# Performance work log

Hardware: AMD Instinct MI355X
Metric: run time of the kernel (lower is better)

## Reference

```python
"""Hybrid decoder trunk: DEPTH layers, each with parallel head groups.

Per layer (sandwich RMSNorm around every sub-layer, post-norm output added to residual):
  1. macaron half-step SwiGLU FFN (residual weight 1/2)
  2. token mixing: one combined input projection whose columns are partitioned among
     three head groups that all read the same normalised input:
       A  stick-breaking attention (4 heads x 64, no positional encoding, strictly causal)
       B  multi-head latent attention (8 heads, low-rank q / kv latents, decoupled rotary key)
       C  short gated convolution (256 channels, y = B * conv3(C * h), causal depthwise)
     group outputs are concatenated (256 + 512 + 256 = D_MODEL) into one output projection
  3. macaron half-step SwiGLU FFN (residual weight 1/2)
  4. per-layer input embedding: p[i] projected to D_MODEL, sigmoid-gated by the residual

Inputs: x (BATCH, SEQ, D_MODEL) f32, p (DEPTH, BATCH, SEQ, 256) f32,
        positions (BATCH, SEQ) int32, per-layer weights stacked on a leading DEPTH axis.
Output: (BATCH, SEQ, D_MODEL).
"""
import jax, jax.numpy as jnp
from jax import lax
import numpy as np

D_MODEL = 1024
BATCH = 8
SEQ = 2048
DEPTH = 2

PLE_DIM = 256
HEAD_DIM = 64
SB_WIDTH = D_MODEL // 4
SB_HEADS = SB_WIDTH // HEAD_DIM
MLA_WIDTH = D_MODEL // 2
MLA_HEADS = MLA_WIDTH // HEAD_DIM
MLA_NOPE_DIM = 64
MLA_ROPE_DIM = 32
MLA_V_DIM = HEAD_DIM
MLA_Q_RANK = 384
MLA_KV_RANK = 256
CONV_WIDTH = D_MODEL // 4
CONV_K = 3
MIX_WIDTH = SB_WIDTH + MLA_WIDTH + CONV_WIDTH
IN_SIZES = (SB_WIDTH, SB_WIDTH, SB_WIDTH,
            MLA_Q_RANK, MLA_KV_RANK, MLA_ROPE_DIM,
            CONV_WIDTH, CONV_WIDTH, CONV_WIDTH)
IN_WIDTH = sum(IN_SIZES)
D_FF = 2816
Q_BLOCK = 128
ROPE_BASE = 10000.0
EPS = 1e-6
NEG_INF = -1e30


def rmsnorm(x, g):
    xf = x.astype(jnp.float32)
    y = xf * lax.rsqrt(jnp.mean(xf * xf, axis=-1, keepdims=True) + EPS)
    return (y * g.astype(jnp.float32)).astype(x.dtype)


def swiglu(x, w_gate, w_up, w_down):
    return (jax.nn.silu(x @ w_gate) * (x @ w_up)) @ w_down


def rope(x, pos):
    half = x.shape[-1] // 2
    inv = ROPE_BASE ** (-jnp.arange(half, dtype=jnp.float32) / half)
    ang = pos.astype(jnp.float32)[..., None] * inv
    cos = jnp.cos(ang)[:, :, None, :]
    sin = jnp.sin(ang)[:, :, None, :]
    xf = x.astype(jnp.float32)
    x1, x2 = xf[..., :half], xf[..., half:]
    return jnp.concatenate([x1 * cos - x2 * sin, x2 * cos + x1 * sin], axis=-1).astype(x.dtype)


def stick_breaking_attention(q, k, v):
    S = q.shape[1]
    scale = q.shape[-1] ** -0.5
    outs = []
    for start in range(0, S, Q_BLOCK):
        end = start + Q_BLOCK
        z = jnp.einsum("bqhd,bkhd->bhqk", q[:, start:end], k[:, :end],
                       preferred_element_type=jnp.float32) * scale
        t_idx = start + jnp.arange(Q_BLOCK)[:, None]
        s_idx = jnp.arange(end)[None, :]
        mask = s_idx < t_idx
        log_not = jnp.where(mask, -jax.nn.softplus(z), 0.0)
        after = lax.cumsum(log_not, axis=3, reverse=True) - log_not
        w = jnp.where(mask, jnp.exp(jax.nn.log_sigmoid(z) + after), 0.0)
        outs.append(jnp.einsum("bhqk,bkhd->bqhd", w.astype(v.dtype), v[:, :end]))
    return jnp.concatenate(outs, axis=1)


def latent_attention(c_q, c_kv, k_rope_raw, pos, g_q, g_kv, w_uq, w_ukv):
    B, S = c_q.shape[0], c_q.shape[1]
    q = (rmsnorm(c_q, g_q) @ w_uq).reshape(B, S, MLA_HEADS, MLA_NOPE_DIM + MLA_ROPE_DIM)
    q_nope, q_rope = q[..., :MLA_NOPE_DIM], rope(q[..., MLA_NOPE_DIM:], pos)
    kv = (rmsnorm(c_kv, g_kv) @ w_ukv).reshape(B, S, MLA_HEADS, MLA_NOPE_DIM + MLA_V_DIM)
    k_nope, v = kv[..., :MLA_NOPE_DIM], kv[..., MLA_NOPE_DIM:]
    k_rope = rope(k_rope_raw[:, :, None, :], pos)[:, :, 0, :]
    scale = (MLA_NOPE_DIM + MLA_ROPE_DIM) ** -0.5
    outs = []
    for start in range(0, S, Q_BLOCK):
        end = start + Q_BLOCK
        sc = (jnp.einsum("bqhd,bkhd->bhqk", q_nope[:, start:end], k_nope[:, :end],
                         preferred_element_type=jnp.float32)
              + jnp.einsum("bqhr,bkr->bhqk", q_rope[:, start:end], k_rope[:, :end],
                           preferred_element_type=jnp.float32)) * scale
        mask = jnp.arange(end)[None, :] <= (start + jnp.arange(Q_BLOCK)[:, None])
        w = jax.nn.softmax(jnp.where(mask, sc, NEG_INF), axis=-1)
        outs.append(jnp.einsum("bhqk,bkhd->bqhd", w.astype(v.dtype), v[:, :end]))
    return jnp.concatenate(outs, axis=1)


def short_gated_conv(b_gate, c_gate, h, w_conv):
    u = c_gate * h
    y = lax.conv_general_dilated(u, w_conv[:, None, :].astype(u.dtype), window_strides=(1,),
                                 padding=[(CONV_K - 1, 0)],
                                 dimension_numbers=("NWC", "WIO", "NWC"),
                                 feature_group_count=u.shape[-1])
    return b_gate * y


def setup_inputs(seed: int = 0) -> dict:
    key = jax.random.key(seed)
    ks = iter(jax.random.split(key, 32))

    def dense(shape, fan_in):
        return jax.random.normal(next(ks), shape, jnp.float32) * fan_in ** -0.5

    def gain(dim):
        return 1.0 + 0.05 * jax.random.normal(next(ks), (DEPTH, dim), jnp.float32)

    x = jax.random.normal(next(ks), (BATCH, SEQ, D_MODEL), jnp.float32)
    p = jax.random.normal(next(ks), (DEPTH, BATCH, SEQ, PLE_DIM), jnp.float32)
    offsets = jax.random.randint(next(ks), (BATCH, 1), 0, 1024, dtype=jnp.int32)
    positions = offsets + jnp.arange(SEQ, dtype=jnp.int32)[None, :]
    return {
        "x": x, "p": p, "positions": positions,
        "g_ffn1_pre": gain(D_MODEL),
        "w1_gate": dense((DEPTH, D_MODEL, D_FF), D_MODEL),
        "w1_up": dense((DEPTH, D_MODEL, D_FF), D_MODEL),
        "w1_down": dense((DEPTH, D_FF, D_MODEL), D_FF),
        "g_ffn1_post": gain(D_MODEL),
        "g_mix_pre": gain(D_MODEL),
        "w_in": dense((DEPTH, D_MODEL, IN_WIDTH), D_MODEL),
        "g_mla_q": gain(MLA_Q_RANK),
        "w_mla_uq": dense((DEPTH, MLA_Q_RANK, MLA_HEADS * (MLA_NOPE_DIM + MLA_ROPE_DIM)), MLA_Q_RANK),
        "g_mla_kv": gain(MLA_KV_RANK),
        "w_mla_ukv": dense((DEPTH, MLA_KV_RANK, MLA_HEADS * (MLA_NOPE_DIM + MLA_V_DIM)), MLA_KV_RANK),
        "w_conv": dense((DEPTH, CONV_K, CONV_WIDTH), CONV_K),
        "w_out": dense((DEPTH, MIX_WIDTH, D_MODEL), MIX_WIDTH),
        "g_mix_post": gain(D_MODEL),
        "g_ffn2_pre": gain(D_MODEL),
        "w2_gate": dense((DEPTH, D_MODEL, D_FF), D_MODEL),
        "w2_up": dense((DEPTH, D_MODEL, D_FF), D_MODEL),
        "w2_down": dense((DEPTH, D_FF, D_MODEL), D_FF),
        "g_ffn2_post": gain(D_MODEL),
        "g_ple_pre": gain(D_MODEL),
        "w_ple_gate": dense((DEPTH, D_MODEL, D_MODEL), D_MODEL),
        "w_ple_proj": dense((DEPTH, PLE_DIM, D_MODEL), PLE_DIM),
        "g_ple_post": gain(D_MODEL),
    }


def reference(x, p, positions, g_ffn1_pre, w1_gate, w1_up, w1_down, g_ffn1_post,
              g_mix_pre, w_in, g_mla_q, w_mla_uq, g_mla_kv, w_mla_ukv, w_conv, w_out,
              g_mix_post, g_ffn2_pre, w2_gate, w2_up, w2_down, g_ffn2_post,
              g_ple_pre, w_ple_gate, w_ple_proj, g_ple_post):
    B, S = x.shape[0], x.shape[1]
    split_at = [int(i) for i in np.cumsum(IN_SIZES)[:-1]]
    for i in range(DEPTH):
        h = rmsnorm(x, g_ffn1_pre[i])
        x = x + 0.5 * rmsnorm(swiglu(h, w1_gate[i], w1_up[i], w1_down[i]), g_ffn1_post[i])

        h = rmsnorm(x, g_mix_pre[i])
        (sb_q, sb_k, sb_v, c_q, c_kv, k_rope_raw,
         cv_b, cv_c, cv_h) = jnp.split(h @ w_in[i], split_at, axis=-1)
        heads = lambda t: t.reshape(B, S, SB_HEADS, HEAD_DIM)
        y_sb = stick_breaking_attention(heads(sb_q), heads(sb_k), heads(sb_v))
        y_mla = latent_attention(c_q, c_kv, k_rope_raw, positions, g_mla_q[i], g_mla_kv[i],
                                 w_mla_uq[i], w_mla_ukv[i])
        y_cv = short_gated_conv(cv_b, cv_c, cv_h, w_conv[i])
        mixed = jnp.concatenate([y_sb.reshape(B, S, SB_WIDTH),
                                 y_mla.reshape(B, S, MLA_WIDTH), y_cv], axis=-1) @ w_out[i]
        x = x + rmsnorm(mixed, g_mix_post[i])

        h = rmsnorm(x, g_ffn2_pre[i])
        x = x + 0.5 * rmsnorm(swiglu(h, w2_gate[i], w2_up[i], w2_down[i]), g_ffn2_post[i])

        h = rmsnorm(x, g_ple_pre[i])
        e = jax.nn.sigmoid(h @ w_ple_gate[i]) * (p[i].astype(x.dtype) @ w_ple_proj[i])
        x = x + rmsnorm(e, g_ple_post[i])
    return x
```

## Files before the change

### kernel.hip

```cpp
#include <hip/hip_runtime.h>
#include <cstdio>
#include <cstdint>
#include <cmath>

typedef unsigned short bf16;
typedef short bf16x8 __attribute__((ext_vector_type(8)));
typedef float f32x4 __attribute__((ext_vector_type(4)));
typedef unsigned u32x4 __attribute__((ext_vector_type(4)));
typedef unsigned u32x2 __attribute__((ext_vector_type(2)));

constexpr int BATCH = 8, SEQ = 2048, T = BATCH * SEQ, D = 1024, FF = 2816, DEPTH = 2;
constexpr int NGU = 2 * FF;
constexpr int NIN = 2304;
constexpr int IN_SBQ = 0, IN_SBK = 256, IN_SBV = 512, IN_CQ = 768, IN_KR = 1152, IN_CKV = 1280, IN_CVB = 1536, IN_CVC = 1792, IN_CVH = 2048;
constexpr int QRANK = 384, KVRANK = 256, NQ = 768, NKV = 1024, PLE = 256;
constexpr float EPS = 1e-6f;

constexpr size_t MiB = 1u << 20;
constexpr size_t WS_CTL = 0;
constexpr size_t WS_SSQ = 1 * MiB;
constexpr size_t WS_SSKV = WS_SSQ + 2 * T * 4;
constexpr size_t WS_ROPE = 2 * MiB;
constexpr size_t WS_W = 4 * MiB;
constexpr size_t WO_GU1 = 0, WO_D1 = WO_GU1 + (size_t)NGU * D, WO_GU2 = WO_D1 + (size_t)D * FF, WO_D2 = WO_GU2 + (size_t)NGU * D,
                 WO_IN = WO_D2 + (size_t)D * FF, WO_UQ = WO_IN + (size_t)NIN * D, WO_UKV = WO_UQ + (size_t)NQ * QRANK,
                 WO_OUT = WO_UKV + (size_t)NKV * KVRANK, WO_PG = WO_OUT + (size_t)D * D, WO_PP = WO_PG + (size_t)D * D,
                 W_LAYER = WO_PP + (size_t)D * PLE;
constexpr size_t WS_HM = 92 * MiB;
constexpr size_t WS_KR = 124 * MiB;
constexpr size_t WS_REG = 125 * MiB;
constexpr size_t WS_IN = WS_REG, WS_QM = WS_REG + 72 * MiB, WS_KV = WS_REG + 96 * MiB;
constexpr size_t WS_HID = WS_REG, WS_Y = WS_REG + 88 * MiB, WS_P16 = WS_REG + 120 * MiB;
constexpr size_t WS_PP = WS_REG;
constexpr size_t WS_END = WS_REG + 128 * MiB;
static_assert(WS_W + 2 * W_LAYER * 2 <= WS_HM, "weights fit");

__device__ __forceinline__ unsigned f2bf(float f) { unsigned u = __float_as_uint(f); return (u + 0x7fffu + ((u >> 16) & 1u)) >> 16; }
__device__ __forceinline__ unsigned pk2(float lo, float hi) { return f2bf(lo) | (f2bf(hi) << 16); }
__device__ __forceinline__ float bf2f(unsigned short b) { return __uint_as_float((unsigned)b << 16); }
__device__ __forceinline__ float wave_sum(float v) {
#pragma unroll
    for (int o = 1; o < 64; o <<= 1) v += __shfl_xor(v, o);
    return v;
}

enum { MAP_ID = 0, MAP_GATE, MAP_UP, MAP_IN, MAP_UQ, MAP_UKV };
__device__ __forceinline__ int dmap(int kind, int c) {
    switch (kind) {
        case MAP_GATE: return 256 * (c >> 7) + (c & 127);
        case MAP_UP:   return 256 * (c >> 7) + 128 + (c & 127);
        case MAP_IN:   return c < 1152 ? c : (c < 1408 ? IN_CKV + (c - 1152) : (c < 1440 ? IN_KR + (c - 1408) : IN_CVB + (c - 1440)));
        case MAP_UQ:   { const int h = c / 96, d = c % 96; return d < 64 ? 64 * h + d : (d < 80 ? 512 + 16 * h + (d - 64) : 640 + 16 * h + (d - 80)); }
        case MAP_UKV:  { const int h = c >> 7, d = c & 127; return d < 64 ? 64 * h + d : 512 + 64 * h + (d - 64); }
        default: return c;
    }
}
__device__ __forceinline__ void prep_item(const float* W, int K, int Nsrc, bf16* WT, int kind, const float* gain, float* scr, int item, int lane) {
    const int nblk = Nsrc / 32, kb = item / nblk, nb = item % nblk, k0 = 64 * kb, n0 = 32 * nb;
#pragma unroll 8
    for (int i = 0; i < 32; ++i) { const int kk = 2 * i + (lane >> 5); float v = W[(size_t)(k0 + kk) * Nsrc + n0 + (lane & 31)]; if (gain) v *= gain[k0 + kk]; scr[kk * 33 + (lane & 31)] = v; }
    __builtin_amdgcn_s_waitcnt(0xc07f); __builtin_amdgcn_wave_barrier();
    const int c = lane & 7;
#pragma unroll
    for (int j = 0; j < 4; ++j) { const int n = (lane >> 3) + 8 * j; const float* s = scr + (8 * c) * 33 + n;
        u32x4 o; o.x = pk2(s[0 * 33], s[1 * 33]); o.y = pk2(s[2 * 33], s[3 * 33]); o.z = pk2(s[4 * 33], s[5 * 33]); o.w = pk2(s[6 * 33], s[7 * 33]);
        *(u32x4*)(WT + (size_t)dmap(kind, n0 + n) * K + k0 + 8 * c) = o; }
    __builtin_amdgcn_s_waitcnt(0xc07f); __builtin_amdgcn_wave_barrier();
}

struct Ptrs {
    const float* x; const float* p; const int* pos;
    const float *g_ffn1_pre, *w1_gate, *w1_up, *w1_down, *g_ffn1_post, *g_mix_pre, *w_in, *g_mla_q, *w_mla_uq, *g_mla_kv, *w_mla_ukv, *w_conv, *w_out,
                *g_mix_post, *g_ffn2_pre, *w2_gate, *w2_up, *w2_down, *g_ffn2_post, *g_ple_pre, *w_ple_gate, *w_ple_proj, *g_ple_post;
    float* out; unsigned char* ws;
};

__device__ __forceinline__ void norm_row_first(const float* xrow, float* Xrow, bf16* hrow, const float* g, int lane) {
    f32x4 v[4]; float s = 0.f;
#pragma unroll
    for (int j = 0; j < 4; ++j) { v[j] = *(const f32x4*)(xrow + 4 * lane + 256 * j); s += (v[j].x * v[j].x + v[j].y * v[j].y) + (v[j].z * v[j].z + v[j].w * v[j].w); }
    const float r = 1.0f / sqrtf(wave_sum(s) * (1.f / D) + EPS);
#pragma unroll
    for (int j = 0; j < 4; ++j) { *(f32x4*)(Xrow + 4 * lane + 256 * j) = v[j]; const f32x4 gg = *(const f32x4*)(g + 4 * lane + 256 * j);
        u32x2 o; o.x = pk2(v[j].x * r * gg.x, v[j].y * r * gg.y); o.y = pk2(v[j].z * r * gg.z, v[j].w * r * gg.w); *(u32x2*)(hrow + 4 * lane + 256 * j) = o; }
}
__device__ __forceinline__ void norm_row_step(const bf16* yrow, float* Xrow, bf16* hrow, float w, const float* g_post, const float* g_next, int lane) {
    f32x4 y[4], x[4]; float s = 0.f;
#pragma unroll
    for (int j = 0; j < 4; ++j) { const u32x2 u = *(const u32x2*)(yrow + 4 * lane + 256 * j);
        y[j].x = __uint_as_float(u.x << 16); y[j].y = __uint_as_float(u.x & 0xffff0000u); y[j].z = __uint_as_float(u.y << 16); y[j].w = __uint_as_float(u.y & 0xffff0000u);
        s += (y[j].x * y[j].x + y[j].y * y[j].y) + (y[j].z * y[j].z + y[j].w * y[j].w); }
    const float r = w / sqrtf(wave_sum(s) * (1.f / D) + EPS); float s2 = 0.f;
#pragma unroll
    for (int j = 0; j < 4; ++j) { const f32x4 gg = *(const f32x4*)(g_post + 4 * lane + 256 * j); x[j] = *(const f32x4*)(Xrow + 4 * lane + 256 * j);
        x[j].x += y[j].x * r * gg.x; x[j].y += y[j].y * r * gg.y; x[j].z += y[j].z * r * gg.z; x[j].w += y[j].w * r * gg.w;
        *(f32x4*)(Xrow + 4 * lane + 256 * j) = x[j]; s2 += (x[j].x * x[j].x + x[j].y * x[j].y) + (x[j].z * x[j].z + x[j].w * x[j].w); }
    if (g_next) { const float r2 = 1.0f / sqrtf(wave_sum(s2) * (1.f / D) + EPS);
#pragma unroll
        for (int j = 0; j < 4; ++j) { const f32x4 gg = *(const f32x4*)(g_next + 4 * lane + 256 * j);
            u32x2 o; o.x = pk2(x[j].x * r2 * gg.x, x[j].y * r2 * gg.y); o.y = pk2(x[j].z * r2 * gg.z, x[j].w * r2 * gg.w); *(u32x2*)(hrow + 4 * lane + 256 * j) = o; } }
}

namespace pg8 {
#define PG8_LAS __attribute__((address_space(3)))
typedef unsigned short bf16_t;
typedef short bf16x8 __attribute__((ext_vector_type(8)));
typedef float f32x4 __attribute__((ext_vector_type(4)));
typedef unsigned u32x4 __attribute__((ext_vector_type(4)));
constexpr int BM = 256, BK = 64, HALF = 128, HTB = HALF * BK * 2  , STAGE_BYTES = 8 * HTB, NXCD = 8, WGM = 8;

__host__ __device__ __forceinline__ int lds_byte(int r, int c) { const int st = (r >> 4) * 2 + (c >> 5), rr = r & 15, cc = c & 31, ob = rr * 64 + cc * 2; return st * 1024 + (ob ^ (((ob >> 9) & 1) << 5)); }
__host__ __device__ __forceinline__ void stage_rc(int b, int& R, int& C) { const int st = b / 1024, sb = b % 1024, swz = sb ^ (((sb >> 9) & 1) << 5); R = (st >> 1) * 16 + swz / 64; C = (st & 1) * 32 + (swz % 64) / 2; }
__host__ __device__ __forceinline__ int perm32(int rho) { const int n = rho >> 4, i = rho & 15; return 8 * (i >> 2) + 4 * n + (i & 3); }

struct Unit { int pm, pn; };
struct Gemm { const bf16_t* A; const bf16_t* Bt; int M, N, K, lda, ldb, pad; };

struct StaticOrder {
    int nM, nN, nwg, G, c;
    __host__ __device__ void init(int M, int N, int G_, int c_) { nM = M / BM; nN = N / BM; nwg = nM * nN; G = G_; c = c_; }
    __host__ __device__ bool next(int i, Unit& u) const {
        const long L = (long)i * G + c; if (L >= nwg) return false;
        int wgid = (int)L; { const int q = nwg / NXCD, r = nwg % NXCD, xcd = wgid % NXCD, off = wgid / NXCD; wgid = (xcd < r ? xcd * (q + 1) : r * (q + 1) + (xcd - r) * q) + off; }
        const int nig = WGM * nN, gid = wgid / nig, fm = gid * WGM, gsz = (nM - fm) < WGM ? (nM - fm) : WGM;
        u.pm = fm + ((wgid % nig) % gsz); u.pn = (wgid % nig) / gsz; return true;
    }
    __device__ __forceinline__ void a_ready(const Unit&) const {}
    __device__ __forceinline__ void done(const Unit&) const {}
};


template <class Epi, class Sched, bool ALIGN_EPI = false, bool SP2 = false>
__device__ __forceinline__ void gemm_phase(PG8_LAS unsigned char* lds, const Gemm g, const Sched& S, const Epi& E) {
    const int tid = threadIdx.x, wid = __builtin_amdgcn_readfirstlane(tid >> 6), lane = tid & 63, wr = wid >> 2, wc = wid & 3, fr = lane & 15, fq = lane >> 4;
    const int K = g.K, nt = K / BK;
    unsigned voffA[2], voffB[2];
#pragma unroll
    for (int i = 0; i < 2; ++i) { int R, C; stage_rc(tid * 16 + i * 8192, R, C); const int Rb = Epi::PERM ? ((R & ~31) + perm32(R & 31)) : R;
        voffA[i] = (unsigned)(R * g.lda + C) * 2u; voffB[i] = (unsigned)(Rb * g.ldb + C) * 2u; }
    const size_t kstep = (size_t)(BK * 2);
    const size_t hstepA = (size_t)HALF * g.lda * 2, hstepB = (size_t)HALF * g.ldb * 2;
    const size_t tstepA = 2 * hstepA, tstepB = 2 * hstepB;
    const unsigned ldsw = (unsigned)wid * 1024u;
    const int aoff = lds_byte(wr * 64 + fr, fq * 8), boff = lds_byte(wc * 32 + fr, fq * 8);
#define PG8_SA(b, h) (((b) * 2 + (h)) * HTB)
#define PG8_SB(b, h) ((4 + (b) * 2 + (h)) * HTB)
#define PG8_STAGE(bufoff, gbase, voff) do { _Pragma("unroll") for (int _i = 0; _i < 2; ++_i) \
        __builtin_amdgcn_global_load_lds((const unsigned*)((const char*)(gbase) + (voff)[_i]), (PG8_LAS unsigned*)(lds + (bufoff) + ldsw + _i * 8192), 16, 0, 0); } while (0)
#define PG8_LDA(dst, b, h) do { _Pragma("unroll") for (int m = 0; m < 4; ++m) _Pragma("unroll") for (int k = 0; k < 2; ++k) dst[m][k] = *(const PG8_LAS bf16x8*)(lds + PG8_SA(b, h) + aoff + m * 2048 + k * 1024); } while (0)
#define PG8_LDB(dst, b, h) do { _Pragma("unroll") for (int n = 0; n < 2; ++n) _Pragma("unroll") for (int k = 0; k < 2; ++k) dst[n][k] = *(const PG8_LAS bf16x8*)(lds + PG8_SB(b, h) + boff + n * 2048 + k * 1024); } while (0)
#define PG8_MMA(ai, bj, At, Bt) do { __builtin_amdgcn_s_setprio(1); _Pragma("unroll") for (int m = 0; m < 4; ++m) _Pragma("unroll") for (int n = 0; n < 2; ++n) _Pragma("unroll") for (int k = 0; k < 2; ++k) \
        acc[ai][bj][m][n] = __builtin_amdgcn_mfma_f32_16x16x32_bf16(Bt[n][k], At[m][k], acc[ai][bj][m][n], 0, 0, 0); __builtin_amdgcn_s_setprio(0); } while (0)
#define PG8_WAIT_V(n) asm volatile("s_waitcnt vmcnt(" #n ")" ::: "memory")
#define PG8_WAIT_L(n) asm volatile("s_waitcnt lgkmcnt(" #n ")" ::: "memory")
#define PG8_BAR __builtin_amdgcn_s_barrier()
#define PG8_SCHED __builtin_amdgcn_sched_barrier(0)
    Unit cur, nxt; int ui = 0;
    if (!S.next(0, cur)) return;
    f32x4 acc[2][2][4][2];
#pragma unroll
    for (int a = 0; a < 2; ++a)
#pragma unroll
        for (int b = 0; b < 2; ++b)
#pragma unroll
            for (int m = 0; m < 4; ++m)
#pragma unroll
                for (int n = 0; n < 2; ++n) acc[a][b][m][n] = (f32x4){0.f, 0.f, 0.f, 0.f};
    bf16x8 At[4][2], B0[2][2], B1[2][2];
    const char* cA = (const char*)g.A + (size_t)cur.pm * tstepA; const char* cB = (const char*)g.Bt + (size_t)cur.pn * tstepB;
    S.a_ready(cur);
    if constexpr (SP2) {
        PG8_STAGE(PG8_SB(0, 0), cB, voffB); PG8_STAGE(PG8_SB(0, 1), cB + hstepB, voffB); PG8_STAGE(PG8_SA(0, 0), cA, voffA); PG8_STAGE(PG8_SA(0, 1), cA + hstepA, voffA);
        if (wr == 1) PG8_BAR;
        PG8_WAIT_V(2); PG8_BAR;
        PG8_STAGE(PG8_SB(1, 0), cB + kstep, voffB); PG8_STAGE(PG8_SA(1, 0), cA + kstep, voffA); PG8_STAGE(PG8_SB(1, 1), cB + hstepB + kstep, voffB);
        PG8_WAIT_V(6); PG8_BAR;
    } else {
        PG8_STAGE(PG8_SB(0, 0), cB, voffB); PG8_STAGE(PG8_SA(0, 0), cA, voffA); PG8_STAGE(PG8_SB(0, 1), cB + hstepB, voffB); PG8_STAGE(PG8_SA(0, 1), cA + hstepA, voffA);
        if (wr == 1) PG8_BAR;
        PG8_WAIT_V(4); PG8_BAR;
        PG8_STAGE(PG8_SB(1, 0), cB + kstep, voffB); PG8_STAGE(PG8_SA(1, 0), cA + kstep, voffA); PG8_STAGE(PG8_SB(1, 1), cB + hstepB + kstep, voffB);
        PG8_WAIT_V(6); PG8_BAR;
    }
    for (;;) {
        const bool has_next = S.next(ui + 1, nxt);
        const char* nA = has_next ? (const char*)g.A + (size_t)nxt.pm * tstepA : cA; const char* nB = has_next ? (const char*)g.Bt + (size_t)nxt.pn * tstepB : cB;
        for (int t = 0; t < nt; t += 2) {
            const bool last = (t == nt - 2);
            const char* a1 = cA + (size_t)(t + 1) * kstep;
            const char* a2 = last ? nA : cA + (size_t)(t + 2) * kstep; const char* b2 = last ? nB : cB + (size_t)(t + 2) * kstep;
            const char* a3 = a2 + kstep; const char* b3 = b2 + kstep;
            if (last && has_next) S.a_ready(nxt);
            if constexpr (SP2) {
            PG8_LDB(B0, 0, 0); PG8_LDB(B1, 0, 1); PG8_SCHED; PG8_LDA(At, 0, 0); PG8_STAGE(PG8_SA(1, 1), a1 + hstepA, voffA);
            PG8_WAIT_V(8); PG8_WAIT_L(0); PG8_BAR; PG8_MMA(0, 0, At, B0); PG8_MMA(0, 1, At, B1); PG8_BAR; PG8_SCHED;
            PG8_LDA(At, 0, 1); PG8_STAGE(PG8_SB(0, 0), b2, voffB); PG8_STAGE(PG8_SB(0, 1), b2 + hstepB, voffB); PG8_STAGE(PG8_SA(0, 0), a2, voffA);
            PG8_WAIT_V(8); PG8_WAIT_L(0); PG8_BAR; PG8_MMA(1, 0, At, B0); PG8_MMA(1, 1, At, B1); PG8_BAR; PG8_SCHED;
            PG8_LDB(B0, 1, 0); PG8_LDB(B1, 1, 1); PG8_SCHED; PG8_LDA(At, 1, 0); PG8_STAGE(PG8_SA(0, 1), a2 + hstepA, voffA);
            PG8_WAIT_V(8); PG8_WAIT_L(0); PG8_BAR; PG8_MMA(0, 0, At, B0); PG8_MMA(0, 1, At, B1); PG8_BAR; PG8_SCHED;
            PG8_LDA(At, 1, 1); PG8_STAGE(PG8_SB(1, 0), b3, voffB); PG8_STAGE(PG8_SB(1, 1), b3 + hstepB, voffB); PG8_STAGE(PG8_SA(1, 0), a3, voffA);
            PG8_WAIT_V(8); PG8_WAIT_L(0); PG8_BAR; PG8_MMA(1, 0, At, B0); PG8_MMA(1, 1, At, B1); PG8_BAR; PG8_SCHED;
            } else {
            PG8_LDB(B0, 0, 0); PG8_SCHED; PG8_LDA(At, 0, 0); PG8_STAGE(PG8_SA(1, 1), a1 + hstepA, voffA);
            PG8_WAIT_L(8); PG8_BAR; PG8_WAIT_L(0); PG8_MMA(0, 0, At, B0); PG8_BAR; PG8_SCHED;
            PG8_LDB(B1, 0, 1); PG8_STAGE(PG8_SB(0, 0), b2, voffB);
            PG8_BAR; PG8_WAIT_L(0); PG8_MMA(0, 1, At, B1); PG8_BAR;
            PG8_LDA(At, 0, 1); PG8_STAGE(PG8_SA(0, 0), a2, voffA);
            PG8_BAR; PG8_WAIT_L(0); PG8_MMA(1, 0, At, B0); PG8_BAR; PG8_SCHED;
            PG8_STAGE(PG8_SB(0, 1), b2 + hstepB, voffB);
            PG8_WAIT_V(6); PG8_BAR; PG8_MMA(1, 1, At, B1); PG8_BAR;
            PG8_LDB(B0, 1, 0); PG8_SCHED; PG8_LDA(At, 1, 0); PG8_STAGE(PG8_SA(0, 1), a2 + hstepA, voffA);
            PG8_WAIT_L(8); PG8_BAR; PG8_WAIT_L(0); PG8_MMA(0, 0, At, B0); PG8_BAR; PG8_SCHED;
            PG8_LDB(B1, 1, 1); PG8_STAGE(PG8_SB(1, 0), b3, voffB);
            PG8_BAR; PG8_WAIT_L(0); PG8_MMA(0, 1, At, B1); PG8_BAR;
            PG8_LDA(At, 1, 1); PG8_STAGE(PG8_SA(1, 0), a3, voffA);
            PG8_BAR; PG8_WAIT_L(0); PG8_MMA(1, 0, At, B0); PG8_BAR; PG8_SCHED;
            PG8_STAGE(PG8_SB(1, 1), b3 + hstepB, voffB);
            PG8_WAIT_V(6); PG8_BAR; PG8_MMA(1, 1, At, B1); PG8_BAR;
            }
        }
        if constexpr (ALIGN_EPI) { if (wr == 0) PG8_BAR; }
        if constexpr (!Epi::AFTER_DRAIN) { E(acc, cur, wr, wc, fr, fq); S.done(cur); }
        if (!has_next) break;
#pragma unroll
        for (int a = 0; a < 2; ++a)
#pragma unroll
            for (int b = 0; b < 2; ++b)
#pragma unroll
                for (int m = 0; m < 4; ++m)
#pragma unroll
                    for (int n = 0; n < 2; ++n) acc[a][b][m][n] = (f32x4){0.f, 0.f, 0.f, 0.f};
        cur = nxt; cA = nA; cB = nB; ++ui;
        if constexpr (ALIGN_EPI) { if (wr == 1) PG8_BAR; }
    }
    PG8_WAIT_V(0);
    if constexpr (!ALIGN_EPI) { if (wr == 0) PG8_BAR; }
    PG8_BAR;
    if constexpr (Epi::AFTER_DRAIN) { E.fused(acc, cur, wr, wc, fr, fq, lds, wid, lane); S.done(cur); }
#undef PG8_SA
#undef PG8_SB
#undef PG8_STAGE
#undef PG8_LDA
#undef PG8_LDB
#undef PG8_MMA
#undef PG8_WAIT_V
#undef PG8_WAIT_L
#undef PG8_BAR
#undef PG8_SCHED
}
}

namespace pg8 {
__device__ __forceinline__ unsigned cvt_pk_bf16(float lo, float hi) { unsigned r; asm volatile("v_cvt_pk_bf16_f32 %0, %1, %2" : "=v"(r) : "v"(lo), "v"(hi)); return r; }
__device__ __forceinline__ float silu_f(float x) { return x * __builtin_amdgcn_rcpf(1.f + __builtin_amdgcn_exp2f(-1.4426950408889634f * x)); }
__device__ __forceinline__ float sigmoid_f(float x) { return __builtin_amdgcn_rcpf(1.f + __builtin_amdgcn_exp2f(-1.4426950408889634f * x)); }
__device__ __forceinline__ u32x4 pack8(const f32x4& a, const f32x4& b) { u32x4 w; w.x = cvt_pk_bf16(a[0], a[1]); w.y = cvt_pk_bf16(a[2], a[3]); w.z = cvt_pk_bf16(b[0], b[1]); w.w = cvt_pk_bf16(b[2], b[3]); return w; }
struct EpiGU {
    static constexpr bool PERM = true, AFTER_DRAIN = false;
    bf16_t* H; int ldh, pad;
    __device__ __forceinline__ void operator()(const f32x4 (&acc)[2][2][4][2], const Unit& u, int wr, int wc, int fr, int fq) const {
        const int row0 = u.pm * BM + wr * 64 + fr, col0 = u.pn * HALF + wc * 32 + 8 * fq;
#pragma unroll
        for (int ai = 0; ai < 2; ++ai)
#pragma unroll
            for (int m = 0; m < 4; ++m) { bf16_t* rowp = H + (size_t)(row0 + ai * HALF + m * 16) * ldh + col0;
                f32x4 h0, h1;
#pragma unroll
                for (int j = 0; j < 4; ++j) { h0[j] = silu_f(acc[ai][0][m][0][j]) * acc[ai][1][m][0][j]; h1[j] = silu_f(acc[ai][0][m][1][j]) * acc[ai][1][m][1][j]; }
                *(u32x4*)rowp = pack8(h0, h1); }
    }
};
template <int KIND> struct EpiStore {
    static constexpr bool PERM = true, AFTER_DRAIN = false;
    bf16_t* O; float* ssq; float* sskv; const float* ss; const float* rt; int ldc; float ssdim;
    __device__ __forceinline__ void operator()(const f32x4 (&acc)[2][2][4][2], const Unit& u, int wr, int wc, int fr, int fq) const {
        const int row0 = u.pm * BM + wr * 64 + fr, col0 = u.pn * BM + wc * 32 + 8 * fq;
#pragma unroll
        for (int ai = 0; ai < 2; ++ai)
#pragma unroll
            for (int m = 0; m < 4; ++m) { const int row = row0 + ai * HALF + m * 16; bf16_t* rowp = O + (size_t)row * ldc + col0;
                f32x4 v[2][2];
#pragma unroll
                for (int bj = 0; bj < 2; ++bj) { v[bj][0] = acc[ai][bj][m][0]; v[bj][1] = acc[ai][bj][m][1]; }
                if (KIND == 2 || KIND == 3) { const float sc = 1.0f / sqrtf(ss[row] / ssdim + 1e-6f);
#pragma unroll
                    for (int bj = 0; bj < 2; ++bj) { v[bj][0] = v[bj][0] * sc; v[bj][1] = v[bj][1] * sc; } }
                if (KIND == 2) { if (u.pn == 2) {
#pragma unroll
                    for (int n = 0; n < 2; ++n) { const f32x4 cs = *(const f32x4*)(rt + (size_t)row * 32 + 8 * (fq & 1) + 4 * n), sn = *(const f32x4*)(rt + (size_t)row * 32 + 16 + 8 * (fq & 1) + 4 * n);
                        const f32x4 x1 = v[0][n], x2 = v[1][n]; v[0][n] = x1 * cs - x2 * sn; v[1][n] = x2 * cs + x1 * sn; } } }
                if (KIND == 1) { if (u.pn >= 3 && u.pn <= 5) { float part = 0.f;
#pragma unroll
                    for (int bj = 0; bj < 2; ++bj) if (bj == 0 || u.pn != 4)
#pragma unroll
                        for (int n = 0; n < 2; ++n) { const f32x4 x = v[bj][n]; part += (x[0] * x[0] + x[1] * x[1]) + (x[2] * x[2] + x[3] * x[3]); }
                    part += __shfl_xor(part, 16); part += __shfl_xor(part, 32);
                    if (fq == 0) atomicAdd((u.pn == 5 ? sskv : ssq) + row, part); } }
#pragma unroll
                for (int bj = 0; bj < 2; ++bj) *(u32x4*)(rowp + bj * HALF) = pack8(v[bj][0], v[bj][1]); }
    }
};
template <bool FIRST> struct EpiPle {
    static constexpr bool PERM = true, AFTER_DRAIN = false;
    float* PP; bf16_t* E; int ldc, pad;
    __device__ __forceinline__ void operator()(const f32x4 (&acc)[2][2][4][2], const Unit& u, int wr, int wc, int fr, int fq) const {
        const int row0 = u.pm * BM + wr * 64 + fr, col0 = u.pn * BM + wc * 32 + 8 * fq;
#pragma unroll
        for (int ai = 0; ai < 2; ++ai)
#pragma unroll
            for (int m = 0; m < 4; ++m) { const size_t off = (size_t)(row0 + ai * HALF + m * 16) * ldc + col0;
#pragma unroll
                for (int bj = 0; bj < 2; ++bj) {
                    if (FIRST) { *(f32x4*)(PP + off + bj * HALF) = acc[ai][bj][m][0]; *(f32x4*)(PP + off + bj * HALF + 4) = acc[ai][bj][m][1]; }
                    else { const f32x4 p0 = *(const f32x4*)(PP + off + bj * HALF), p1 = *(const f32x4*)(PP + off + bj * HALF + 4); f32x4 e0, e1;
#pragma unroll
                        for (int j = 0; j < 4; ++j) { e0[j] = sigmoid_f(acc[ai][bj][m][0][j]) * p0[j]; e1[j] = sigmoid_f(acc[ai][bj][m][1][j]) * p1[j]; }
                        *(u32x4*)(E + off + bj * HALF) = pack8(e0, e1); } } }
    }
};
}
constexpr int GEMM_LDS = 131072;
template <class Epi> __global__ void __launch_bounds__(512, 2) k_pg8(pg8::Gemm g, Epi e) {
    extern __shared__ __attribute__((aligned(16))) unsigned char lds[];
    pg8::StaticOrder S; S.init(g.M, g.N, (int)gridDim.x, (int)blockIdx.x);
    pg8::gemm_phase<Epi, pg8::StaticOrder, true, true>((PG8_LAS unsigned char*)lds, g, S, e);
}
template <class Epi> static void pgemm(hipStream_t st, const bf16* A, int lda, const bf16* Bt, int ldb, int N, int K, const Epi& e) {
    static bool once = false;
    if (!once) { once = true; if (hipFuncSetAttribute((const void*)k_pg8<Epi>, hipFuncAttributeMaxDynamicSharedMemorySize, GEMM_LDS) != hipSuccess) fprintf(stderr, "hipFuncSetAttribute failed\n"); }
    pg8::Gemm g{A, Bt, T, N, K, lda, ldb, 0};
    hipLaunchKernelGGL(k_pg8<Epi>, dim3(256), dim3(512), GEMM_LDS, st, g, e);
}


namespace att {
#define ATT_LAS __attribute__((address_space(3)))
typedef float f32x16 __attribute__((ext_vector_type(16)));
typedef short s16x4 __attribute__((ext_vector_type(4)));
typedef float f32x2_t __attribute__((ext_vector_type(2)));
typedef __bf16 bf16x2_t __attribute__((ext_vector_type(2)));
__device__ __forceinline__ unsigned cvtpk(float lo, float hi) { f32x2_t v = {lo, hi}; bf16x2_t b = __builtin_convertvector(v, bf16x2_t); return __builtin_bit_cast(unsigned, b); }
__device__ __forceinline__ int rho(int kp) { const int h = kp >> 4, r = kp & 15; return (r & 3) + 8 * (r >> 2) + 4 * h; }
__device__ __forceinline__ float swap_other(float v) { auto rr = __builtin_amdgcn_permlane32_swap(__float_as_uint(v), __float_as_uint(v), false, false);
    return (threadIdx.x & 32) ? __uint_as_float(rr[0]) : __uint_as_float(rr[1]); }
struct AttnP { const bf16* IN; const bf16* QM; const bf16* KV; const bf16* KR; bf16* HM; };
constexpr int VSTR = 192;
constexpr int ATT_LDS = 2 * 64 * (208 + VSTR) + 64;
constexpr float L2E = 1.4426950408889634f;

template <bool SB> __device__ __forceinline__ void attn_unit(ATT_LAS unsigned char* lds, const AttnP& P, int b, int h, int qb) {
    constexpr int DKS = SB ? 4 : 6, KSTR = SB ? 144 : 208, KBUF = 64 * KSTR, VBUF = 64 * VSTR, BUF = KBUF + VBUF;
    const int tid = threadIdx.x, lane = tid & 63, wid = __builtin_amdgcn_readfirstlane(tid >> 6), r32 = lane & 31, hh = lane >> 5;
    const size_t row0 = (size_t)b * SEQ;
    const int R0 = qb * 256, qrow = R0 + 32 * wid + r32;
    ATT_LAS int* flags = (ATT_LAS int*)(lds + 2 * 64 * (208 + VSTR));
    bf16x8 qf[DKS];
    if (SB) { const bf16* q = P.IN + (row0 + qrow) * NIN + IN_SBQ + 64 * h;
#pragma unroll
        for (int ks = 0; ks < 4; ++ks) qf[ks] = *(const bf16x8*)(q + 16 * ks + 8 * hh); }
    else { const bf16* q = P.QM + (row0 + qrow) * NQ;
#pragma unroll
        for (int ks = 0; ks < 4; ++ks) qf[ks] = *(const bf16x8*)(q + 64 * h + 16 * ks + 8 * hh);
        qf[DKS - 2] = *(const bf16x8*)(q + 512 + 16 * h + 8 * hh); qf[DKS - 1] = *(const bf16x8*)(q + 640 + 16 * h + 8 * hh); }
    const int skey = tid >> 3, sch = tid & 7, srow = 32 * (skey >> 5) + rho(skey & 31);
    const int rkey = (tid >> 2) & 63, rrow = 32 * (rkey >> 5) + rho(rkey & 31);
    const bf16* kg = SB ? P.IN + (row0 + skey) * NIN + IN_SBK + 64 * h + 8 * sch : P.KV + (row0 + skey) * NKV + 64 * h + 8 * sch;
    const bf16* vg = SB ? P.IN + (row0 + skey) * NIN + IN_SBV + 64 * h + 8 * sch : P.KV + (row0 + skey) * NKV + 512 + 64 * h + 8 * sch;
    const bf16* rg = P.KR + (row0 + rkey) * 32 + 8 * (tid & 3);
    const size_t kvpitch = SB ? NIN : NKV;
    const int kdst = srow * KSTR + 16 * sch, vdst = KBUF + srow * VSTR + 16 * sch, rdst = rrow * KSTR + 128 + 16 * (tid & 3);
    const int jhi = 4 * qb + 3, ntiles = jhi + 1, jw = 4 * qb + (wid >> 1);
    const int kfr = r32 * KSTR + 16 * hh;
    const int vfr = KBUF + (4 * hh + ((lane & 15) >> 2)) * VSTR + (16 * ((lane >> 4) & 1) + 4 * (lane & 3)) * 2;
    f32x16 o0 = {}, o1 = {};
    float carry = 0.f;
    float lsum = 0.f;
    if (!SB) carry = -1e30f;
    constexpr float CS = SB ? 0.125f * L2E : 0.10206207261596575f * L2E;
    u32x4 kreg, vreg, rreg = {};
#define ATT_TILE(i) (SB ? (jhi - (i)) : (i))
#define ATT_LOAD(j) do { kreg = *(const u32x4*)(kg + (size_t)(j) * 64 * kvpitch); vreg = *(const u32x4*)(vg + (size_t)(j) * 64 * kvpitch); if (!SB && tid < 256) rreg = *(const u32x4*)(rg + (size_t)(j) * 64 * 32); } while (0)
#define ATT_WRITE(st) do { *(ATT_LAS u32x4*)(lds + (st) * BUF + kdst) = kreg; *(ATT_LAS u32x4*)(lds + (st) * BUF + vdst) = vreg; if (!SB && tid < 256) *(ATT_LAS u32x4*)(lds + (st) * BUF + rdst) = rreg; } while (0)
    ATT_LOAD(ATT_TILE(0)); ATT_WRITE(0);
    __syncthreads();
    bool wdone = false;
    for (int i = 0; i < ntiles; ++i) {
        const int j = ATT_TILE(i), st = i & 1;
        if (i + 1 < ntiles) ATT_LOAD(ATT_TILE(i + 1));
        if (j <= jw && !wdone) {
            ATT_LAS unsigned char* kb = lds + st * BUF;
            f32x16 s0 = {}, s1 = {};
#pragma unroll
            for (int ks = 0; ks < DKS; ++ks) {
                const bf16x8 k0 = *(const ATT_LAS bf16x8*)(kb + kfr + 32 * ks), k1 = *(const ATT_LAS bf16x8*)(kb + kfr + 32 * KSTR + 32 * ks);
                s0 = __builtin_amdgcn_mfma_f32_32x32x16_bf16(k0, qf[ks], s0, 0, 0, 0); s1 = __builtin_amdgcn_mfma_f32_32x32x16_bf16(k1, qf[ks], s1, 0, 0, 0); }
            const int key0 = 64 * j + 16 * hh;
            unsigned pw[2][8];
            if (SB) {
                const bool msk = (64 * j + 63 >= R0 + 32 * wid);
                float run1 = 0.f, run0 = 0.f;
#pragma unroll
                for (int r = 15; r >= 0; --r) { const float zl = fminf(s1[r] * CS, 126.f); float sp = __builtin_amdgcn_logf(1.f + __builtin_amdgcn_exp2f(zl)); float ls = zl - sp + run1;
                    if (msk && (key0 + 32 + r >= qrow)) { sp = 0.f; ls = -1e30f; } s1[r] = ls; run1 -= sp; }
#pragma unroll
                for (int r = 15; r >= 0; --r) { const float zl = fminf(s0[r] * CS, 126.f); float sp = __builtin_amdgcn_logf(1.f + __builtin_amdgcn_exp2f(zl)); float ls = zl - sp + run0;
                    if (msk && (key0 + r >= qrow)) { sp = 0.f; ls = -1e30f; } s0[r] = ls; run0 -= sp; }
                const float oth1 = swap_other(run1), oth0 = swap_other(run0);
                const float base1 = carry + (hh == 0 ? oth1 : 0.f);
                const float base0 = carry + run1 + oth1 + (hh == 0 ? oth0 : 0.f);
                carry += (run1 + oth1) + (run0 + oth0);
#pragma unroll
                for (int r = 0; r < 16; ++r) { s1[r] = __builtin_amdgcn_exp2f(s1[r] + base1); s0[r] = __builtin_amdgcn_exp2f(s0[r] + base0); }
            } else {
                const bool msk = (64 * j + 63 > R0 + 32 * wid);
                if (msk) {
#pragma unroll
                    for (int r = 0; r < 16; ++r) { if (key0 + r > qrow) s0[r] = -1e30f; if (key0 + 32 + r > qrow) s1[r] = -1e30f; } }
                float mx = fmaxf(s0[0], s1[0]);
#pragma unroll
                for (int r = 1; r < 16; ++r) mx = fmaxf(mx, fmaxf(s0[r], s1[r]));
                mx = fmaxf(mx, swap_other(mx));
                const float mn = fmaxf(carry, mx), alpha = __builtin_amdgcn_exp2f((carry - mn) * CS), mc = mn * CS; carry = mn;
                float ps = 0.f;
#pragma unroll
                for (int r = 0; r < 16; ++r) { s0[r] = __builtin_amdgcn_exp2f(s0[r] * CS - mc); s1[r] = __builtin_amdgcn_exp2f(s1[r] * CS - mc); ps += s0[r] + s1[r]; }
                lsum = lsum * alpha + ps;
#pragma unroll
                for (int r = 0; r < 16; ++r) { o0[r] *= alpha; o1[r] *= alpha; }
            }
#pragma unroll
            for (int t = 0; t < 8; ++t) { pw[0][t] = cvtpk(s0[2 * t], s0[2 * t + 1]); pw[1][t] = cvtpk(s1[2 * t], s1[2 * t + 1]); }
#pragma unroll
            for (int blk = 0; blk < 2; ++blk)
#pragma unroll
                for (int sx = 0; sx < 2; ++sx) {
                    const u32x4 pfu = {pw[blk][4 * sx], pw[blk][4 * sx + 1], pw[blk][4 * sx + 2], pw[blk][4 * sx + 3]}; const bf16x8 pf = __builtin_bit_cast(bf16x8, pfu);
#pragma unroll
                    for (int dblk = 0; dblk < 2; ++dblk) {
                        ATT_LAS unsigned char* vp = kb + vfr + (32 * blk + 16 * sx) * VSTR + 64 * dblk;
                        const s16x4 lo = __builtin_bit_cast(s16x4, __builtin_amdgcn_ds_read_tr16_b64_v4i16((ATT_LAS s16x4*)vp));
                        const s16x4 hi = __builtin_bit_cast(s16x4, __builtin_amdgcn_ds_read_tr16_b64_v4i16((ATT_LAS s16x4*)(vp + 8 * VSTR)));
                        const bf16x8 vf = {lo[0], lo[1], lo[2], lo[3], hi[0], hi[1], hi[2], hi[3]};
                        if (dblk == 0) o0 = __builtin_amdgcn_mfma_f32_32x32x16_bf16(vf, pf, o0, 0, 0, 0); else o1 = __builtin_amdgcn_mfma_f32_32x32x16_bf16(vf, pf, o1, 0, 0, 0);
                    }
                }
            if (SB) wdone = __all(carry < -160.f) != 0;
        }
        if (i + 1 < ntiles) ATT_WRITE(st ^ 1);
        if (SB) { if (lane == 0) flags[st * 8 + wid] = wdone ? 1 : 0; }
        __syncthreads();
        if (SB) { int all = 1;
#pragma unroll
            for (int w = 0; w < 8; ++w) all &= flags[st * 8 + w];
            if (all) break; }
    }
    float inv = 1.f;
    if (!SB) { const float lt = lsum + swap_other(lsum); inv = 1.f / lt; }
    bf16* orow = P.HM + (row0 + qrow) * D + (SB ? 64 * h : 256 + 64 * h) + 4 * hh;
#pragma unroll
    for (int g = 0; g < 4; ++g) {
        u32x2 w0, w1; w0.x = cvtpk(o0[4 * g] * inv, o0[4 * g + 1] * inv); w0.y = cvtpk(o0[4 * g + 2] * inv, o0[4 * g + 3] * inv);
        w1.x = cvtpk(o1[4 * g] * inv, o1[4 * g + 1] * inv); w1.y = cvtpk(o1[4 * g + 2] * inv, o1[4 * g + 3] * inv);
        *(u32x2*)(orow + 8 * g) = w0; *(u32x2*)(orow + 32 + 8 * g) = w1; }
    __syncthreads();
#undef ATT_TILE
#undef ATT_LOAD
#undef ATT_WRITE
}
constexpr int N_ATT_UNITS = 768;
__device__ __forceinline__ void attn_run_unit(ATT_LAS unsigned char* lds, const AttnP& P, int u) {
    if (u < 512) { const int qb = 7 - (u >> 6), bh = u & 63; attn_unit<false>(lds, P, bh >> 3, bh & 7, qb); }
    else { const int v = u - 512, qb = 7 - (v >> 5), bh = v & 31; attn_unit<true>(lds, P, bh >> 2, bh & 3, qb); }
}
}
__global__ void __launch_bounds__(512, 2) k_attn(att::AttnP P) {
    extern __shared__ __attribute__((aligned(16))) unsigned char lds[];
    att::attn_run_unit((ATT_LAS unsigned char*)lds, P, (int)blockIdx.x);
}

__global__ void __launch_bounds__(256) k_prep(Ptrs P) {
    __shared__ float scr_all[4][64 * 33];
    const int lane = threadIdx.x & 63, wv = threadIdx.x >> 6; float* scr = scr_all[wv];
    const int gw = blockIdx.x * 4 + wv, NGW = gridDim.x * 4;
    bf16* WB = (bf16*)(P.ws + WS_W);
    constexpr int I_G = (D / 64) * (FF / 32), I_D = (FF / 64) * (D / 32), I_IN = (D / 64) * (2208 / 32), I_UQ = (QRANK / 64) * (NQ / 32), I_UKV = (KVRANK / 64) * (NKV / 32),
                  I_O = (D / 64) * (D / 32), I_PP = (PLE / 64) * (D / 32);
    constexpr int I_LAYER = 6 * I_G + I_IN + I_UQ + I_UKV + 2 * I_O + I_PP;
    static_assert(I_G == I_D, "items");
    for (int it = gw; it < DEPTH * I_LAYER; it += NGW) {
        const int l = it / I_LAYER; int r = it % I_LAYER; bf16* wl = WB + (size_t)l * W_LAYER;
        const size_t oFF = (size_t)l * D * FF;
        if (r < I_G) { prep_item(P.w1_gate + oFF, D, FF, wl + WO_GU1, MAP_GATE, nullptr, scr, r, lane); continue; } r -= I_G;
        if (r < I_G) { prep_item(P.w1_up + oFF, D, FF, wl + WO_GU1, MAP_UP, nullptr, scr, r, lane); continue; } r -= I_G;
        if (r < I_D) { prep_item(P.w1_down + oFF, FF, D, wl + WO_D1, MAP_ID, nullptr, scr, r, lane); continue; } r -= I_D;
        if (r < I_G) { prep_item(P.w2_gate + oFF, D, FF, wl + WO_GU2, MAP_GATE, nullptr, scr, r, lane); continue; } r -= I_G;
        if (r < I_G) { prep_item(P.w2_up + oFF, D, FF, wl + WO_GU2, MAP_UP, nullptr, scr, r, lane); continue; } r -= I_G;
        if (r < I_D) { prep_item(P.w2_down + oFF, FF, D, wl + WO_D2, MAP_ID, nullptr, scr, r, lane); continue; } r -= I_D;
        if (r < I_IN) { prep_item(P.w_in + (size_t)l * D * 2208, D, 2208, wl + WO_IN, MAP_IN, nullptr, scr, r, lane); continue; } r -= I_IN;
        if (r < I_UQ) { prep_item(P.w_mla_uq + (size_t)l * QRANK * NQ, QRANK, NQ, wl + WO_UQ, MAP_UQ, P.g_mla_q + l * QRANK, scr, r, lane); continue; } r -= I_UQ;
        if (r < I_UKV) { prep_item(P.w_mla_ukv + (size_t)l * KVRANK * NKV, KVRANK, NKV, wl + WO_UKV, MAP_UKV, P.g_mla_kv + l * KVRANK, scr, r, lane); continue; } r -= I_UKV;
        if (r < I_O) { prep_item(P.w_out + (size_t)l * D * D, D, D, wl + WO_OUT, MAP_ID, nullptr, scr, r, lane); continue; } r -= I_O;
        if (r < I_O) { prep_item(P.w_ple_gate + (size_t)l * D * D, D, D, wl + WO_PG, MAP_ID, nullptr, scr, r, lane); continue; } r -= I_O;
        prep_item(P.w_ple_proj + (size_t)l * PLE * D, PLE, D, wl + WO_PP, MAP_ID, nullptr, scr, r, lane);
    }
    { const int gt = blockIdx.x * 256 + threadIdx.x, NT = gridDim.x * 256;
      for (int i = gt; i < DEPTH * 96 * (D / 8); i += NT) { const int l = i / (96 * (D / 8)), r = i % (96 * (D / 8)); *(u32x4*)(WB + (size_t)l * W_LAYER + WO_IN + (size_t)(1184 + r / (D / 8)) * D + (r % (D / 8)) * 8) = (u32x4){0u, 0u, 0u, 0u}; }
      float* rt = (float*)(P.ws + WS_ROPE);
      for (int i = gt; i < T * 16; i += NT) { const int t = i >> 4, j = i & 15; const double inv = pow(10000.0, -(double)j / 16.0); const double a = (double)P.pos[t] * inv; rt[t * 32 + j] = (float)cos(a); rt[t * 32 + 16 + j] = (float)sin(a); }
      float* ss = (float*)(P.ws + WS_SSQ);
      for (int i = gt; i < 4 * T; i += NT) ss[i] = 0.f; }
    bf16* HM = (bf16*)(P.ws + WS_HM);
    for (int m = gw; m < T; m += NGW) norm_row_first(P.x + (size_t)m * D, P.out + (size_t)m * D, HM + (size_t)m * D, P.g_ffn1_pre, lane);
}

__global__ void __launch_bounds__(256) k_norm_step(const bf16* Y, float* X, bf16* HM, float w, const float* g_post, const float* g_next) {
    const int lane = threadIdx.x & 63, gw = blockIdx.x * 4 + (threadIdx.x >> 6), NGW = gridDim.x * 4;
    for (int m = gw; m < T; m += NGW) norm_row_step(Y + (size_t)m * D, X + (size_t)m * D, HM + (size_t)m * D, w, g_post, g_next, lane);
}

struct GArgs { const bf16* A; int lda; const bf16* Bt; int ldb; int K; void* C; int ldc; const float* aux; float auxdim; };
template <int MODE> __global__ void __launch_bounds__(256) k_gemm(GArgs g) {
    __shared__ __attribute__((aligned(16))) bf16 sA[64][40];
    __shared__ __attribute__((aligned(16))) bf16 sB[64][40];
    const int tid = threadIdx.x, lane = tid & 63, wv = tid >> 6;
    const int m0 = blockIdx.y * 64;
    const int nbase = (MODE == 1) ? 256 * (blockIdx.x >> 2) + 32 * (blockIdx.x & 3) : blockIdx.x * 64;
#define NB(i) (nbase + ((MODE == 1) ? (((i) >> 1) * 128 + ((i) & 1) * 16) : 16 * (i)))
    f32x4 acc[4];
#pragma unroll
    for (int i = 0; i < 4; ++i) acc[i] = (f32x4){0.f, 0.f, 0.f, 0.f};
    const int sr = tid >> 2, sc = (tid & 3) * 8;
    const bf16* ap = g.A + (size_t)(m0 + sr) * g.lda + sc;
    const bf16* bp = g.Bt + (size_t)(NB(sr >> 4) + (sr & 15)) * g.ldb + sc;
    for (int k0 = 0; k0 < g.K; k0 += 32) {
        const u32x4 va = *(const u32x4*)(ap + k0), vb = *(const u32x4*)(bp + k0);
        __syncthreads();
        *(u32x4*)&sA[sr][sc] = va; *(u32x4*)&sB[sr][sc] = vb;
        __syncthreads();
        const bf16x8 a = *(const bf16x8*)&sA[16 * wv + (lane & 15)][8 * (lane >> 4)];
#pragma unroll
        for (int i = 0; i < 4; ++i) { const bf16x8 b = *(const bf16x8*)&sB[16 * i + (lane & 15)][8 * (lane >> 4)]; acc[i] = __builtin_amdgcn_mfma_f32_16x16x32_bf16(a, b, acc[i], 0, 0, 0); }
    }
#pragma unroll
    for (int r = 0; r < 4; ++r) {
        const int row = m0 + 16 * wv + 4 * (lane >> 4) + r;
        if (MODE == 1) {
#pragma unroll
            for (int i = 0; i < 2; ++i) { const float gv = acc[i][r], uv = acc[i + 2][r]; const float hv = gv / (1.f + __expf(-gv)) * uv;
                const int hcol = 128 * (blockIdx.x >> 2) + 32 * (blockIdx.x & 3) + 16 * i + (lane & 15); ((bf16*)g.C)[(size_t)row * g.ldc + hcol] = (bf16)f2bf(hv); }
        } else {
            float sc2 = 1.f; if (MODE == 2) sc2 = 1.0f / sqrtf(g.aux[row] / g.auxdim + EPS);
#pragma unroll
            for (int i = 0; i < 4; ++i) { const int col = NB(i) + (lane & 15); float v = acc[i][r];
                if (MODE == 0) ((bf16*)g.C)[(size_t)row * g.ldc + col] = (bf16)f2bf(v);
                if (MODE == 2) ((bf16*)g.C)[(size_t)row * g.ldc + col] = (bf16)f2bf(v * sc2);
                if (MODE == 3) ((float*)g.C)[(size_t)row * g.ldc + col] = v;
                if (MODE == 4) { const float e = g.aux[(size_t)row * D + col] / (1.f + __expf(-v)); ((bf16*)g.C)[(size_t)row * g.ldc + col] = (bf16)f2bf(e); } }
        }
    }
}

__global__ void __launch_bounds__(256) k_rowss(const bf16* IN, float* ssq, float* sskv) {
    const int lane = threadIdx.x & 63, gw = blockIdx.x * 4 + (threadIdx.x >> 6), NGW = gridDim.x * 4;
    for (int m = gw; m < T; m += NGW) { const bf16* r = IN + (size_t)m * NIN; float a = 0.f, b = 0.f;
        for (int c = lane; c < QRANK; c += 64) { const float v = bf2f(r[IN_CQ + c]); a += v * v; }
        for (int c = lane; c < KVRANK; c += 64) { const float v = bf2f(r[IN_CKV + c]); b += v * v; }
        a = wave_sum(a); b = wave_sum(b); if (lane == 0) { ssq[m] = a; sskv[m] = b; } }
}
__global__ void __launch_bounds__(256) k_mix_elem(const bf16* IN, const float* rt, const float* wconv, bf16* KR, bf16* HM) {
    const int gt = blockIdx.x * 256 + threadIdx.x, NT = gridDim.x * 256;
    for (int i = gt; i < T * 16; i += NT) { const int t = i >> 4, j = i & 15; const float c = rt[t * 32 + j], s = rt[t * 32 + 16 + j];
        const float x1 = bf2f(IN[(size_t)t * NIN + IN_KR + j]), x2 = bf2f(IN[(size_t)t * NIN + IN_KR + 16 + j]);
        KR[t * 32 + j] = (bf16)f2bf(x1 * c - x2 * s); KR[t * 32 + 16 + j] = (bf16)f2bf(x2 * c + x1 * s); }
    for (int i = gt; i < T * 256; i += NT) { const int t = i >> 8, c = i & 255, tt = t % SEQ; const bf16* r = IN + (size_t)t * NIN; float acc = 0.f;
#pragma unroll
        for (int j = 0; j < 3; ++j) { const int dt = 2 - j; if (tt - dt >= 0) { const bf16* rr = r - (size_t)dt * NIN; acc += wconv[j * 256 + c] * (bf2f(rr[IN_CVC + c]) * bf2f(rr[IN_CVH + c])); } }
        HM[(size_t)t * D + 768 + c] = (bf16)f2bf(bf2f(r[IN_CVB + c]) * acc); }
}
__global__ void __launch_bounds__(256) k_rope_q(bf16* QM, const float* rt) {
    const int gt = blockIdx.x * 256 + threadIdx.x, NT = gridDim.x * 256;
    for (int i = gt; i < T * 128; i += NT) { const int t = i >> 7, c = i & 127, j = c & 15; const float cs = rt[t * 32 + j], sn = rt[t * 32 + 16 + j];
        bf16* q = QM + (size_t)t * NQ; const float x1 = bf2f(q[512 + c]), x2 = bf2f(q[640 + c]);
        q[512 + c] = (bf16)f2bf(x1 * cs - x2 * sn); q[640 + c] = (bf16)f2bf(x2 * cs + x1 * sn); }
}
__global__ void __launch_bounds__(256) k_cvt_p(const float* p, bf16* P16) {
    const int gt = blockIdx.x * 256 + threadIdx.x, NT = gridDim.x * 256;
    for (int i = gt; i < T * PLE / 4; i += NT) { const f32x4 v = *(const f32x4*)(p + 4 * (size_t)i); u32x2 o; o.x = pk2(v.x, v.y); o.y = pk2(v.z, v.w); *(u32x2*)(P16 + 4 * (size_t)i) = o; }
}

__global__ void __launch_bounds__(256) k_sb_attn(const bf16* IN, bf16* HM) {
    const int b = blockIdx.z, h = blockIdx.y, t = blockIdx.x * 256 + threadIdx.x;
    const bf16* base = IN + (size_t)b * SEQ * NIN;
    float q[64], o[64];
    { const bf16* qr = base + (size_t)t * NIN + IN_SBQ + 64 * h;
#pragma unroll
      for (int d = 0; d < 64; ++d) { q[d] = bf2f(qr[d]) * 0.125f; o[d] = 0.f; } }
    const int tmax = __builtin_amdgcn_readfirstlane(blockIdx.x * 256 + (threadIdx.x | 63));
    float after = 0.f;
    for (int s = tmax - 1; s >= 0; --s) {
        const bf16* kr = base + (size_t)s * NIN + IN_SBK + 64 * h; const bf16* vr = base + (size_t)s * NIN + IN_SBV + 64 * h;
        float z = 0.f;
#pragma unroll
        for (int d = 0; d < 64; ++d) z += q[d] * bf2f(kr[d]);
        if (s < t) {
            const float l1p = log1pf(__expf(-fabsf(z)));
            const float sp = fmaxf(z, 0.f) + l1p, ls = fminf(z, 0.f) - l1p;
            const float w = __expf(ls + after); after -= sp;
#pragma unroll
            for (int d = 0; d < 64; ++d) o[d] += w * bf2f(vr[d]);
        }
    }
    bf16* orow = HM + ((size_t)b * SEQ + t) * D + 64 * h;
#pragma unroll
    for (int d = 0; d < 64; ++d) orow[d] = (bf16)f2bf(o[d]);
}
__global__ void __launch_bounds__(256) k_mla_attn(const bf16* QM, const bf16* KV, const bf16* KR, bf16* HM) {
    const int b = blockIdx.z, h = blockIdx.y, t = blockIdx.x * 256 + threadIdx.x;
    const size_t r0 = (size_t)b * SEQ;
    float q[96], o[64];
    { const bf16* qr = QM + (r0 + t) * NQ; const float sc = 0.10206207261596575f;
#pragma unroll
      for (int d = 0; d < 64; ++d) { q[d] = bf2f(qr[64 * h + d]) * sc; o[d] = 0.f; }
#pragma unroll
      for (int d = 0; d < 16; ++d) { q[64 + d] = bf2f(qr[512 + 16 * h + d]) * sc; q[80 + d] = bf2f(qr[640 + 16 * h + d]) * sc; } }
    const int tmax = __builtin_amdgcn_readfirstlane(blockIdx.x * 256 + (threadIdx.x | 63));
    float m = -1e30f, l = 0.f;
    for (int s = 0; s <= tmax; ++s) {
        const bf16* kn = KV + (r0 + s) * NKV + 64 * h; const bf16* vr = KV + (r0 + s) * NKV + 512 + 64 * h; const bf16* kr = KR + (r0 + s) * 32;
        float z = 0.f;
#pragma unroll
        for (int d = 0; d < 64; ++d) z += q[d] * bf2f(kn[d]);
#pragma unroll
        for (int d = 0; d < 32; ++d) z += q[64 + d] * bf2f(kr[d]);
        if (s <= t) {
            const float mn = fmaxf(m, z), al = __expf(m - mn), pw = __expf(z - mn);
            l = l * al + pw; m = mn;
#pragma unroll
            for (int d = 0; d < 64; ++d) o[d] = o[d] * al + pw * bf2f(vr[d]);
        }
    }
    const float il = 1.f / l;
    bf16* orow = HM + (r0 + t) * D + 256 + 64 * h;
#pragma unroll
    for (int d = 0; d < 64; ++d) orow[d] = (bf16)f2bf(o[d] * il);
}

template <int MODE> static void gemm(hipStream_t st, const bf16* A, int lda, const bf16* Bt, int ldb, int N, int K, void* C, int ldc, const float* aux, float auxdim) {
    GArgs g{A, lda, Bt, ldb, K, C, ldc, aux, auxdim};
    dim3 grid(MODE == 1 ? (N / 256) * 4 : N / 64, T / 64);
    hipLaunchKernelGGL(k_gemm<MODE>, grid, dim3(256), 0, st, g);
}

extern "C" void kernel_launch(void* const* d_in, const int* in_sizes, int n_in, void* d_out, int out_size, void* d_ws, size_t ws_size, hipStream_t stream) {
    if (n_in != 26 || out_size != T * D || ws_size < WS_END) { fprintf(stderr, "kernel_launch: unexpected shapes n_in %d out %d ws %zu\n", n_in, out_size, ws_size); return; }
    Ptrs P{};
    P.x = (const float*)d_in[0]; P.p = (const float*)d_in[1]; P.pos = (const int*)d_in[2];
    const float** f = &P.g_ffn1_pre; for (int i = 0; i < 23; ++i) f[i] = (const float*)d_in[3 + i];
    P.out = (float*)d_out; P.ws = (unsigned char*)d_ws;
    unsigned char* ws = P.ws;
    bf16* WB = (bf16*)(ws + WS_W); bf16* HM = (bf16*)(ws + WS_HM); bf16* KR = (bf16*)(ws + WS_KR); bf16* IN = (bf16*)(ws + WS_IN); bf16* QM = (bf16*)(ws + WS_QM);
    bf16* KV = (bf16*)(ws + WS_KV); bf16* HID = (bf16*)(ws + WS_HID); bf16* Y = (bf16*)(ws + WS_Y); bf16* P16 = (bf16*)(ws + WS_P16); float* PP = (float*)(ws + WS_PP);
    float* SSQ = (float*)(ws + WS_SSQ); float* SSKV = (float*)(ws + WS_SSKV); float* RT = (float*)(ws + WS_ROPE); float* X = P.out;
    hipLaunchKernelGGL(k_prep, dim3(1024), dim3(256), 0, stream, P);
    for (int l = 0; l < DEPTH; ++l) {
        bf16* wl = WB + (size_t)l * W_LAYER;
        pgemm(stream, HM, D, wl + WO_GU1, D, NGU, D, pg8::EpiGU{HID, FF, 0});
        pgemm(stream, HID, FF, wl + WO_D1, FF, D, FF, pg8::EpiStore<0>{Y, nullptr, nullptr, nullptr, nullptr, D, 0.f});
        hipLaunchKernelGGL(k_norm_step, dim3(1024), dim3(256), 0, stream, Y, X, HM, 0.5f, P.g_ffn1_post + l * D, P.g_mix_pre + l * D);
        pgemm(stream, HM, D, wl + WO_IN, D, NIN, D, pg8::EpiStore<1>{IN, SSQ + l * T, SSKV + l * T, nullptr, nullptr, NIN, 0.f});
        hipLaunchKernelGGL(k_mix_elem, dim3(1024), dim3(256), 0, stream, IN, RT, P.w_conv + l * 3 * 256, KR, HM);
        pgemm(stream, IN + IN_CQ, NIN, wl + WO_UQ, QRANK, NQ, QRANK, pg8::EpiStore<2>{QM, nullptr, nullptr, SSQ + l * T, RT, NQ, (float)QRANK});
        pgemm(stream, IN + IN_CKV, NIN, wl + WO_UKV, KVRANK, NKV, KVRANK, pg8::EpiStore<3>{KV, nullptr, nullptr, SSKV + l * T, nullptr, NKV, (float)KVRANK});
        { static bool once = false; if (!once) { once = true; (void)hipFuncSetAttribute((const void*)k_attn, hipFuncAttributeMaxDynamicSharedMemorySize, att::ATT_LDS); }
          att::AttnP AP{IN, QM, KV, KR, HM}; hipLaunchKernelGGL(k_attn, dim3(att::N_ATT_UNITS), dim3(512), att::ATT_LDS, stream, AP); }
        pgemm(stream, HM, D, wl + WO_OUT, D, D, D, pg8::EpiStore<0>{Y, nullptr, nullptr, nullptr, nullptr, D, 0.f});
        hipLaunchKernelGGL(k_norm_step, dim3(1024), dim3(256), 0, stream, Y, X, HM, 1.0f, P.g_mix_post + l * D, P.g_ffn2_pre + l * D);
        pgemm(stream, HM, D, wl + WO_GU2, D, NGU, D, pg8::EpiGU{HID, FF, 0});
        pgemm(stream, HID, FF, wl + WO_D2, FF, D, FF, pg8::EpiStore<0>{Y, nullptr, nullptr, nullptr, nullptr, D, 0.f});
        hipLaunchKernelGGL(k_norm_step, dim3(1024), dim3(256), 0, stream, Y, X, HM, 0.5f, P.g_ffn2_post + l * D, P.g_ple_pre + l * D);
        hipLaunchKernelGGL(k_cvt_p, dim3(1024), dim3(256), 0, stream, P.p + (size_t)l * T * PLE, P16);
        pgemm(stream, P16, PLE, wl + WO_PP, PLE, D, PLE, pg8::EpiPle<true>{PP, nullptr, D, 0});
        pgemm(stream, HM, D, wl + WO_PG, D, D, D, pg8::EpiPle<false>{PP, Y, D, 0});
        hipLaunchKernelGGL(k_norm_step, dim3(1024), dim3(256), 0, stream, Y, X, HM, 1.0f, P.g_ple_post + l * D, (const float*)(l + 1 < DEPTH ? P.g_ffn1_pre + (l + 1) * D : nullptr));
    }
}
```

Baseline: 2.002 ms.

## Fuse all per-layer launches into one persistent cooperative megakernel with grid barriers

```diff
diff --git a/kernel.hip b/kernel.hip
--- a/kernel.hip
+++ b/kernel.hip
@@ -44,6 +44,8 @@
     return v;
 }
 
+__device__ __forceinline__ int lane_id_v() { int l; asm volatile("v_mbcnt_lo_u32_b32 %0, -1, 0\n\tv_mbcnt_hi_u32_b32 %0, -1, %0" : "=v"(l)); return l; }
+__device__ __forceinline__ int wave_id_s() { return __builtin_amdgcn_readfirstlane((int)threadIdx.x >> 6); }
 enum { MAP_ID = 0, MAP_GATE, MAP_UP, MAP_IN, MAP_UQ, MAP_UKV };
 __device__ __forceinline__ int dmap(int kind, int c) {
     switch (kind) {
@@ -131,8 +133,9 @@
 
 
 template <class Epi, class Sched, bool ALIGN_EPI = false, bool SP2 = false>
-__device__ __forceinline__ void gemm_phase(PG8_LAS unsigned char* lds, const Gemm g, const Sched& S, const Epi& E) {
-    const int tid = threadIdx.x, wid = __builtin_amdgcn_readfirstlane(tid >> 6), lane = tid & 63, wr = wid >> 2, wc = wid & 3, fr = lane & 15, fq = lane >> 4;
+__device__ __forceinline__ void gemm_phase(PG8_LAS unsigned char* lds, const Gemm g, const Sched& S, const Epi& E, int wave_s) {
+    const int lane = lane_id_v(), wid = wave_s, tid = wid * 64 + lane,
+              wr = wid >> 2, wc = wid & 3, fr = lane & 15, fq = lane >> 4;
     const int K = g.K, nt = K / BK;
     unsigned voffA[2], voffB[2];
 #pragma unroll
@@ -220,7 +223,7 @@
             }
         }
         if constexpr (ALIGN_EPI) { if (wr == 0) PG8_BAR; }
-        if constexpr (!Epi::AFTER_DRAIN) { E(acc, cur, wr, wc, fr, fq); S.done(cur); }
+        if constexpr (!Epi::AFTER_DRAIN) { const int l2_ = lane_id_v(); E(acc, cur, wr, wc, l2_ & 15, l2_ >> 4); S.done(cur); }
         if (!has_next) break;
 #pragma unroll
         for (int a = 0; a < 2; ++a)
@@ -236,7 +239,7 @@
     PG8_WAIT_V(0);
     if constexpr (!ALIGN_EPI) { if (wr == 0) PG8_BAR; }
     PG8_BAR;
-    if constexpr (Epi::AFTER_DRAIN) { E.fused(acc, cur, wr, wc, fr, fq, lds, wid, lane); S.done(cur); }
+    if constexpr (Epi::AFTER_DRAIN) { const int l2_ = lane_id_v(); E.fused(acc, cur, wr, wc, l2_ & 15, l2_ >> 4, lds, wid, l2_); S.done(cur); }
 #undef PG8_SA
 #undef PG8_SB
 #undef PG8_STAGE
@@ -319,20 +322,6 @@
     }
 };
 }
-constexpr int GEMM_LDS = 131072;
-template <class Epi> __global__ void __launch_bounds__(512, 2) k_pg8(pg8::Gemm g, Epi e) {
-    extern __shared__ __attribute__((aligned(16))) unsigned char lds[];
-    pg8::StaticOrder S; S.init(g.M, g.N, (int)gridDim.x, (int)blockIdx.x);
-    pg8::gemm_phase<Epi, pg8::StaticOrder, true, true>((PG8_LAS unsigned char*)lds, g, S, e);
-}
-template <class Epi> static void pgemm(hipStream_t st, const bf16* A, int lda, const bf16* Bt, int ldb, int N, int K, const Epi& e) {
-    static bool once = false;
-    if (!once) { once = true; if (hipFuncSetAttribute((const void*)k_pg8<Epi>, hipFuncAttributeMaxDynamicSharedMemorySize, GEMM_LDS) != hipSuccess) fprintf(stderr, "hipFuncSetAttribute failed\n"); }
-    pg8::Gemm g{A, Bt, T, N, K, lda, ldb, 0};
-    hipLaunchKernelGGL(k_pg8<Epi>, dim3(256), dim3(512), GEMM_LDS, st, g, e);
-}
-
-
 namespace att {
 #define ATT_LAS __attribute__((address_space(3)))
 typedef float f32x16 __attribute__((ext_vector_type(16)));
@@ -341,16 +330,16 @@
 typedef __bf16 bf16x2_t __attribute__((ext_vector_type(2)));
 __device__ __forceinline__ unsigned cvtpk(float lo, float hi) { f32x2_t v = {lo, hi}; bf16x2_t b = __builtin_convertvector(v, bf16x2_t); return __builtin_bit_cast(unsigned, b); }
 __device__ __forceinline__ int rho(int kp) { const int h = kp >> 4, r = kp & 15; return (r & 3) + 8 * (r >> 2) + 4 * h; }
-__device__ __forceinline__ float swap_other(float v) { auto rr = __builtin_amdgcn_permlane32_swap(__float_as_uint(v), __float_as_uint(v), false, false);
-    return (threadIdx.x & 32) ? __uint_as_float(rr[0]) : __uint_as_float(rr[1]); }
+__device__ __forceinline__ float swap_other(float v, int hh) { auto rr = __builtin_amdgcn_permlane32_swap(__float_as_uint(v), __float_as_uint(v), false, false);
+    return hh ? __uint_as_float(rr[0]) : __uint_as_float(rr[1]); }
 struct AttnP { const bf16* IN; const bf16* QM; const bf16* KV; const bf16* KR; bf16* HM; };
 constexpr int VSTR = 192;
 constexpr int ATT_LDS = 2 * 64 * (208 + VSTR) + 64;
 constexpr float L2E = 1.4426950408889634f;
 
-template <bool SB> __device__ __forceinline__ void attn_unit(ATT_LAS unsigned char* lds, const AttnP& P, int b, int h, int qb) {
+template <bool SB> __device__ __forceinline__ void attn_unit(ATT_LAS unsigned char* lds, const AttnP& P, int b, int h, int qb, int wave_s) {
     constexpr int DKS = SB ? 4 : 6, KSTR = SB ? 144 : 208, KBUF = 64 * KSTR, VBUF = 64 * VSTR, BUF = KBUF + VBUF;
-    const int tid = threadIdx.x, lane = tid & 63, wid = __builtin_amdgcn_readfirstlane(tid >> 6), r32 = lane & 31, hh = lane >> 5;
+    const int lane = lane_id_v(), wid = wave_s, tid = wid * 64 + lane, r32 = lane & 31, hh = lane >> 5;
     const size_t row0 = (size_t)b * SEQ;
     const int R0 = qb * 256, qrow = R0 + 32 * wid + r32;
     ATT_LAS int* flags = (ATT_LAS int*)(lds + 2 * 64 * (208 + VSTR));
@@ -405,7 +394,7 @@
 #pragma unroll
                 for (int r = 15; r >= 0; --r) { const float zl = fminf(s0[r] * CS, 126.f); float sp = __builtin_amdgcn_logf(1.f + __builtin_amdgcn_exp2f(zl)); float ls = zl - sp + run0;
                     if (msk && (key0 + r >= qrow)) { sp = 0.f; ls = -1e30f; } s0[r] = ls; run0 -= sp; }
-                const float oth1 = swap_other(run1), oth0 = swap_other(run0);
+                const float oth1 = swap_other(run1, hh), oth0 = swap_other(run0, hh);
                 const float base1 = carry + (hh == 0 ? oth1 : 0.f);
                 const float base0 = carry + run1 + oth1 + (hh == 0 ? oth0 : 0.f);
                 carry += (run1 + oth1) + (run0 + oth0);
@@ -419,7 +408,7 @@
                 float mx = fmaxf(s0[0], s1[0]);
 #pragma unroll
                 for (int r = 1; r < 16; ++r) mx = fmaxf(mx, fmaxf(s0[r], s1[r]));
-                mx = fmaxf(mx, swap_other(mx));
+                mx = fmaxf(mx, swap_other(mx, hh));
                 const float mn = fmaxf(carry, mx), alpha = __builtin_amdgcn_exp2f((carry - mn) * CS), mc = mn * CS; carry = mn;
                 float ps = 0.f;
 #pragma unroll
@@ -455,7 +444,7 @@
             if (all) break; }
     }
     float inv = 1.f;
-    if (!SB) { const float lt = lsum + swap_other(lsum); inv = 1.f / lt; }
+    if (!SB) { const float lt = lsum + swap_other(lsum, hh); inv = 1.f / lt; }
     bf16* orow = P.HM + (row0 + qrow) * D + (SB ? 64 * h : 256 + 64 * h) + 4 * hh;
 #pragma unroll
     for (int g = 0; g < 4; ++g) {
@@ -468,219 +457,221 @@
 #undef ATT_WRITE
 }
 constexpr int N_ATT_UNITS = 768;
-__device__ __forceinline__ void attn_run_unit(ATT_LAS unsigned char* lds, const AttnP& P, int u) {
-    if (u < 512) { const int qb = 7 - (u >> 6), bh = u & 63; attn_unit<false>(lds, P, bh >> 3, bh & 7, qb); }
-    else { const int v = u - 512, qb = 7 - (v >> 5), bh = v & 31; attn_unit<true>(lds, P, bh >> 2, bh & 3, qb); }
-}
-}
-__global__ void __launch_bounds__(512, 2) k_attn(att::AttnP P) {
-    extern __shared__ __attribute__((aligned(16))) unsigned char lds[];
-    att::attn_run_unit((ATT_LAS unsigned char*)lds, P, (int)blockIdx.x);
-}
-
-__global__ void __launch_bounds__(256) k_prep(Ptrs P) {
-    __shared__ float scr_all[4][64 * 33];
-    const int lane = threadIdx.x & 63, wv = threadIdx.x >> 6; float* scr = scr_all[wv];
-    const int gw = blockIdx.x * 4 + wv, NGW = gridDim.x * 4;
-    bf16* WB = (bf16*)(P.ws + WS_W);
-    constexpr int I_G = (D / 64) * (FF / 32), I_D = (FF / 64) * (D / 32), I_IN = (D / 64) * (2208 / 32), I_UQ = (QRANK / 64) * (NQ / 32), I_UKV = (KVRANK / 64) * (NKV / 32),
-                  I_O = (D / 64) * (D / 32), I_PP = (PLE / 64) * (D / 32);
-    constexpr int I_LAYER = 6 * I_G + I_IN + I_UQ + I_UKV + 2 * I_O + I_PP;
-    static_assert(I_G == I_D, "items");
-    for (int it = gw; it < DEPTH * I_LAYER; it += NGW) {
-        const int l = it / I_LAYER; int r = it % I_LAYER; bf16* wl = WB + (size_t)l * W_LAYER;
-        const size_t oFF = (size_t)l * D * FF;
-        if (r < I_G) { prep_item(P.w1_gate + oFF, D, FF, wl + WO_GU1, MAP_GATE, nullptr, scr, r, lane); continue; } r -= I_G;
-        if (r < I_G) { prep_item(P.w1_up + oFF, D, FF, wl + WO_GU1, MAP_UP, nullptr, scr, r, lane); continue; } r -= I_G;
-        if (r < I_D) { prep_item(P.w1_down + oFF, FF, D, wl + WO_D1, MAP_ID, nullptr, scr, r, lane); continue; } r -= I_D;
-        if (r < I_G) { prep_item(P.w2_gate + oFF, D, FF, wl + WO_GU2, MAP_GATE, nullptr, scr, r, lane); continue; } r -= I_G;
-        if (r < I_G) { prep_item(P.w2_up + oFF, D, FF, wl + WO_GU2, MAP_UP, nullptr, scr, r, lane); continue; } r -= I_G;
-        if (r < I_D) { prep_item(P.w2_down + oFF, FF, D, wl + WO_D2, MAP_ID, nullptr, scr, r, lane); continue; } r -= I_D;
-        if (r < I_IN) { prep_item(P.w_in + (size_t)l * D * 2208, D, 2208, wl + WO_IN, MAP_IN, nullptr, scr, r, lane); continue; } r -= I_IN;
-        if (r < I_UQ) { prep_item(P.w_mla_uq + (size_t)l * QRANK * NQ, QRANK, NQ, wl + WO_UQ, MAP_UQ, P.g_mla_q + l * QRANK, scr, r, lane); continue; } r -= I_UQ;
-        if (r < I_UKV) { prep_item(P.w_mla_ukv + (size_t)l * KVRANK * NKV, KVRANK, NKV, wl + WO_UKV, MAP_UKV, P.g_mla_kv + l * KVRANK, scr, r, lane); continue; } r -= I_UKV;
-        if (r < I_O) { prep_item(P.w_out + (size_t)l * D * D, D, D, wl + WO_OUT, MAP_ID, nullptr, scr, r, lane); continue; } r -= I_O;
-        if (r < I_O) { prep_item(P.w_ple_gate + (size_t)l * D * D, D, D, wl + WO_PG, MAP_ID, nullptr, scr, r, lane); continue; } r -= I_O;
-        prep_item(P.w_ple_proj + (size_t)l * PLE * D, PLE, D, wl + WO_PP, MAP_ID, nullptr, scr, r, lane);
-    }
-    { const int gt = blockIdx.x * 256 + threadIdx.x, NT = gridDim.x * 256;
-      for (int i = gt; i < DEPTH * 96 * (D / 8); i += NT) { const int l = i / (96 * (D / 8)), r = i % (96 * (D / 8)); *(u32x4*)(WB + (size_t)l * W_LAYER + WO_IN + (size_t)(1184 + r / (D / 8)) * D + (r % (D / 8)) * 8) = (u32x4){0u, 0u, 0u, 0u}; }
-      float* rt = (float*)(P.ws + WS_ROPE);
-      for (int i = gt; i < T * 16; i += NT) { const int t = i >> 4, j = i & 15; const double inv = pow(10000.0, -(double)j / 16.0); const double a = (double)P.pos[t] * inv; rt[t * 32 + j] = (float)cos(a); rt[t * 32 + 16 + j] = (float)sin(a); }
-      float* ss = (float*)(P.ws + WS_SSQ);
-      for (int i = gt; i < 4 * T; i += NT) ss[i] = 0.f; }
-    bf16* HM = (bf16*)(P.ws + WS_HM);
-    for (int m = gw; m < T; m += NGW) norm_row_first(P.x + (size_t)m * D, P.out + (size_t)m * D, HM + (size_t)m * D, P.g_ffn1_pre, lane);
-}
-
-__global__ void __launch_bounds__(256) k_norm_step(const bf16* Y, float* X, bf16* HM, float w, const float* g_post, const float* g_next) {
-    const int lane = threadIdx.x & 63, gw = blockIdx.x * 4 + (threadIdx.x >> 6), NGW = gridDim.x * 4;
-    for (int m = gw; m < T; m += NGW) norm_row_step(Y + (size_t)m * D, X + (size_t)m * D, HM + (size_t)m * D, w, g_post, g_next, lane);
-}
-
-struct GArgs { const bf16* A; int lda; const bf16* Bt; int ldb; int K; void* C; int ldc; const float* aux; float auxdim; };
-template <int MODE> __global__ void __launch_bounds__(256) k_gemm(GArgs g) {
-    __shared__ __attribute__((aligned(16))) bf16 sA[64][40];
-    __shared__ __attribute__((aligned(16))) bf16 sB[64][40];
-    const int tid = threadIdx.x, lane = tid & 63, wv = tid >> 6;
-    const int m0 = blockIdx.y * 64;
-    const int nbase = (MODE == 1) ? 256 * (blockIdx.x >> 2) + 32 * (blockIdx.x & 3) : blockIdx.x * 64;
-#define NB(i) (nbase + ((MODE == 1) ? (((i) >> 1) * 128 + ((i) & 1) * 16) : 16 * (i)))
-    f32x4 acc[4];
-#pragma unroll
-    for (int i = 0; i < 4; ++i) acc[i] = (f32x4){0.f, 0.f, 0.f, 0.f};
-    const int sr = tid >> 2, sc = (tid & 3) * 8;
-    const bf16* ap = g.A + (size_t)(m0 + sr) * g.lda + sc;
-    const bf16* bp = g.Bt + (size_t)(NB(sr >> 4) + (sr & 15)) * g.ldb + sc;
-    for (int k0 = 0; k0 < g.K; k0 += 32) {
-        const u32x4 va = *(const u32x4*)(ap + k0), vb = *(const u32x4*)(bp + k0);
-        __syncthreads();
-        *(u32x4*)&sA[sr][sc] = va; *(u32x4*)&sB[sr][sc] = vb;
-        __syncthreads();
-        const bf16x8 a = *(const bf16x8*)&sA[16 * wv + (lane & 15)][8 * (lane >> 4)];
-#pragma unroll
-        for (int i = 0; i < 4; ++i) { const bf16x8 b = *(const bf16x8*)&sB[16 * i + (lane & 15)][8 * (lane >> 4)]; acc[i] = __builtin_amdgcn_mfma_f32_16x16x32_bf16(a, b, acc[i], 0, 0, 0); }
-    }
-#pragma unroll
-    for (int r = 0; r < 4; ++r) {
-        const int row = m0 + 16 * wv + 4 * (lane >> 4) + r;
-        if (MODE == 1) {
-#pragma unroll
-            for (int i = 0; i < 2; ++i) { const float gv = acc[i][r], uv = acc[i + 2][r]; const float hv = gv / (1.f + __expf(-gv)) * uv;
-                const int hcol = 128 * (blockIdx.x >> 2) + 32 * (blockIdx.x & 3) + 16 * i + (lane & 15); ((bf16*)g.C)[(size_t)row * g.ldc + hcol] = (bf16)f2bf(hv); }
+__device__ __forceinline__ void attn_run_unit(ATT_LAS unsigned char* lds, const AttnP& P, int u, int wave_s) {
+    if (u < 512) { const int qb = 7 - (u >> 6), bh = u & 63; attn_unit<false>(lds, P, bh >> 3, bh & 7, qb, wave_s); }
+    else { const int v = u - 512, qb = 7 - (v >> 5), bh = v & 31; attn_unit<true>(lds, P, bh >> 2, bh & 3, qb, wave_s); }
+}
+}
+
+#define GAS __attribute__((address_space(1)))
+#define LAS __attribute__((address_space(3)))
+typedef GAS unsigned gu32;
+#define RLX_AGENT __ATOMIC_RELAXED, __HIP_MEMORY_SCOPE_AGENT
+#define XB_TMO      128
+#define XB_XCNT(j)  (256  + 64 * (j))
+#define XB_XSUB(j)  (1280 + 64 * (j))
+#define XB_XGEN(j)  (2304 + 64 * (j))
+#define XB_TOP      3328
+#define XB_TOPGEN   3392
+#define XCD_BAR_WORDS 3456
+#define XB_SPIN_CAP (1u << 22)
+__device__ __forceinline__ unsigned xb_ld(unsigned* p)              { return __hip_atomic_load(p, __ATOMIC_RELAXED, __HIP_MEMORY_SCOPE_AGENT); }
+__device__ __forceinline__ unsigned xb_add(unsigned* p, unsigned v) { return __hip_atomic_fetch_add(p, v, __ATOMIC_RELAXED, __HIP_MEMORY_SCOPE_AGENT); }
+__device__ __forceinline__ unsigned xb_xcc_id() { return (unsigned)__builtin_amdgcn_s_getreg((3 << 11) | 20) & 0xFu; }
+#define XB_SPIN(cond, bar) do { unsigned _sp = 0; while (cond) { __builtin_amdgcn_s_sleep(1); \
+    if ((++_sp & 255u) == 0u) { if (xb_ld(&(bar)[XB_TMO])) break; if (_sp > XB_SPIN_CAP) { atomicAdd(&(bar)[XB_TMO], 1u); break; } } } } while (0)
+struct XcdBarrier { unsigned* bar; unsigned x; volatile LAS unsigned* st; };
+__device__ __forceinline__ XcdBarrier xcd_barrier_post(unsigned* bar, volatile LAS unsigned* st) {
+    XcdBarrier b; b.bar = bar; b.x = xb_xcc_id(); b.st = st;
+    if (wave_id_s() == 0 && lane_id_v() == 0) (void)xb_add(&bar[XB_XCNT(b.x)], 1u);
+    return b;
+}
+__device__ __forceinline__ void xcd_barrier_complete(unsigned* bar, unsigned x, unsigned& nloc, unsigned& nx) {
+    const unsigned G = gridDim.x * gridDim.y * gridDim.z;
+    unsigned sum, cnt, mine, sp = 0u;
+    for (;;) {
+        sum = 0u; cnt = 0u; mine = 0u;
+#pragma unroll
+        for (unsigned j = 0; j < 16; ++j) { const unsigned c = xb_ld(&bar[XB_XCNT(j)]); sum += c; cnt += (c > 0u) ? 1u : 0u; mine = (j == x) ? c : mine; }
+        if (sum == G) break;
+        __builtin_amdgcn_s_sleep(1);
+        if ((++sp & 255u) == 0u) { if (xb_ld(&bar[XB_TMO])) break; if (sp > XB_SPIN_CAP) { atomicAdd(&bar[XB_TMO], 1u); break; } }
+    }
+    nloc = mine > 0u ? mine : 1u; nx = cnt > 0u ? cnt : 1u;
+}
+__device__ __forceinline__ void xcd_barrier(const XcdBarrier& b, int wave_s) {
+    asm volatile("s_waitcnt vmcnt(0)" ::: "memory");
+    __syncthreads();
+    if (wave_s == 0 && lane_id_v() == 0) {
+        unsigned* bar = b.bar; asm volatile("" : "+s"(bar));
+        __builtin_amdgcn_s_waitcnt(0);
+        unsigned nloc = b.st[0], nx = b.st[1];
+        if (nloc == 0u) { xcd_barrier_complete(bar, b.x, nloc, nx); b.st[0] = nloc; b.st[1] = nx; }
+        const unsigned old = xb_add(&bar[XB_XSUB(b.x)], 1u);
+        const unsigned gen = old / nloc;
+        if (old + 1u == (gen + 1u) * nloc) {
+            __builtin_amdgcn_fence(__ATOMIC_RELEASE, "agent");
+            asm volatile("s_waitcnt vmcnt(0)" ::: "memory");
+            const unsigned og = xb_add(&bar[XB_TOP], 1u);
+            const unsigned tg = og / nx;
+            if (og + 1u == (tg + 1u) * nx) xb_add(&bar[XB_TOPGEN], 1u);
+            else XB_SPIN(xb_ld(&bar[XB_TOPGEN]) == tg, bar);
+            __builtin_amdgcn_fence(__ATOMIC_ACQUIRE, "agent");
+            xb_add(&bar[XB_XGEN(b.x)], 1u);
+            asm volatile("s_waitcnt vmcnt(0)" ::: "memory");
         } else {
-            float sc2 = 1.f; if (MODE == 2) sc2 = 1.0f / sqrtf(g.aux[row] / g.auxdim + EPS);
-#pragma unroll
-            for (int i = 0; i < 4; ++i) { const int col = NB(i) + (lane & 15); float v = acc[i][r];
-                if (MODE == 0) ((bf16*)g.C)[(size_t)row * g.ldc + col] = (bf16)f2bf(v);
-                if (MODE == 2) ((bf16*)g.C)[(size_t)row * g.ldc + col] = (bf16)f2bf(v * sc2);
-                if (MODE == 3) ((float*)g.C)[(size_t)row * g.ldc + col] = v;
-                if (MODE == 4) { const float e = g.aux[(size_t)row * D + col] / (1.f + __expf(-v)); ((bf16*)g.C)[(size_t)row * g.ldc + col] = (bf16)f2bf(e); } }
+            XB_SPIN(xb_ld(&bar[XB_XGEN(b.x)]) == gen, bar);
+            __builtin_amdgcn_fence(__ATOMIC_ACQUIRE, "agent");
+            asm volatile("s_waitcnt vmcnt(0)" ::: "memory");
         }
     }
-}
-
-__global__ void __launch_bounds__(256) k_rowss(const bf16* IN, float* ssq, float* sskv) {
-    const int lane = threadIdx.x & 63, gw = blockIdx.x * 4 + (threadIdx.x >> 6), NGW = gridDim.x * 4;
-    for (int m = gw; m < T; m += NGW) { const bf16* r = IN + (size_t)m * NIN; float a = 0.f, b = 0.f;
-        for (int c = lane; c < QRANK; c += 64) { const float v = bf2f(r[IN_CQ + c]); a += v * v; }
-        for (int c = lane; c < KVRANK; c += 64) { const float v = bf2f(r[IN_CKV + c]); b += v * v; }
-        a = wave_sum(a); b = wave_sum(b); if (lane == 0) { ssq[m] = a; sskv[m] = b; } }
-}
-__global__ void __launch_bounds__(256) k_mix_elem(const bf16* IN, const float* rt, const float* wconv, bf16* KR, bf16* HM) {
-    const int gt = blockIdx.x * 256 + threadIdx.x, NT = gridDim.x * 256;
-    for (int i = gt; i < T * 16; i += NT) { const int t = i >> 4, j = i & 15; const float c = rt[t * 32 + j], s = rt[t * 32 + 16 + j];
-        const float x1 = bf2f(IN[(size_t)t * NIN + IN_KR + j]), x2 = bf2f(IN[(size_t)t * NIN + IN_KR + 16 + j]);
-        KR[t * 32 + j] = (bf16)f2bf(x1 * c - x2 * s); KR[t * 32 + 16 + j] = (bf16)f2bf(x2 * c + x1 * s); }
-    for (int i = gt; i < T * 256; i += NT) { const int t = i >> 8, c = i & 255, tt = t % SEQ; const bf16* r = IN + (size_t)t * NIN; float acc = 0.f;
-#pragma unroll
-        for (int j = 0; j < 3; ++j) { const int dt = 2 - j; if (tt - dt >= 0) { const bf16* rr = r - (size_t)dt * NIN; acc += wconv[j * 256 + c] * (bf2f(rr[IN_CVC + c]) * bf2f(rr[IN_CVH + c])); } }
-        HM[(size_t)t * D + 768 + c] = (bf16)f2bf(bf2f(r[IN_CVB + c]) * acc); }
-}
-__global__ void __launch_bounds__(256) k_rope_q(bf16* QM, const float* rt) {
-    const int gt = blockIdx.x * 256 + threadIdx.x, NT = gridDim.x * 256;
-    for (int i = gt; i < T * 128; i += NT) { const int t = i >> 7, c = i & 127, j = c & 15; const float cs = rt[t * 32 + j], sn = rt[t * 32 + 16 + j];
-        bf16* q = QM + (size_t)t * NQ; const float x1 = bf2f(q[512 + c]), x2 = bf2f(q[640 + c]);
-        q[512 + c] = (bf16)f2bf(x1 * cs - x2 * sn); q[640 + c] = (bf16)f2bf(x2 * cs + x1 * sn); }
-}
-__global__ void __launch_bounds__(256) k_cvt_p(const float* p, bf16* P16) {
-    const int gt = blockIdx.x * 256 + threadIdx.x, NT = gridDim.x * 256;
-    for (int i = gt; i < T * PLE / 4; i += NT) { const f32x4 v = *(const f32x4*)(p + 4 * (size_t)i); u32x2 o; o.x = pk2(v.x, v.y); o.y = pk2(v.z, v.w); *(u32x2*)(P16 + 4 * (size_t)i) = o; }
-}
-
-__global__ void __launch_bounds__(256) k_sb_attn(const bf16* IN, bf16* HM) {
-    const int b = blockIdx.z, h = blockIdx.y, t = blockIdx.x * 256 + threadIdx.x;
-    const bf16* base = IN + (size_t)b * SEQ * NIN;
-    float q[64], o[64];
-    { const bf16* qr = base + (size_t)t * NIN + IN_SBQ + 64 * h;
-#pragma unroll
-      for (int d = 0; d < 64; ++d) { q[d] = bf2f(qr[d]) * 0.125f; o[d] = 0.f; } }
-    const int tmax = __builtin_amdgcn_readfirstlane(blockIdx.x * 256 + (threadIdx.x | 63));
-    float after = 0.f;
-    for (int s = tmax - 1; s >= 0; --s) {
-        const bf16* kr = base + (size_t)s * NIN + IN_SBK + 64 * h; const bf16* vr = base + (size_t)s * NIN + IN_SBV + 64 * h;
-        float z = 0.f;
-#pragma unroll
-        for (int d = 0; d < 64; ++d) z += q[d] * bf2f(kr[d]);
-        if (s < t) {
-            const float l1p = log1pf(__expf(-fabsf(z)));
-            const float sp = fmaxf(z, 0.f) + l1p, ls = fminf(z, 0.f) - l1p;
-            const float w = __expf(ls + after); after -= sp;
-#pragma unroll
-            for (int d = 0; d < 64; ++d) o[d] += w * bf2f(vr[d]);
+    __syncthreads();
+}
+
+constexpr int RING_BYTES = 131072, LDSCTL_OFF = RING_BYTES, MISC_OFF = LDSCTL_OFF + 320, LDS_BYTES = 147456;
+constexpr int CW_BAR = 4096, CW_ATT = 16384;
+constexpr size_t CTL_ZERO_BYTES = 256 * 1024;
+
+#define PA(f) (({ const __attribute__((address_space(4))) Ptrs* k_ = (const __attribute__((address_space(4))) Ptrs*)__builtin_amdgcn_kernarg_segment_ptr(); asm volatile("" : "+s"(k_)); k_; })->f)
+__global__ void __launch_bounds__(512, 2) mega_fwd(Ptrs P) {
+    extern __shared__ __attribute__((aligned(16))) unsigned char lds_raw[];
+    LAS unsigned char* lds = (LAS unsigned char*)lds_raw;
+    volatile LAS unsigned* MISC = (volatile LAS unsigned*)(lds + MISC_OFF);
+    const int wave = wave_id_s();
+#define lane lane_id_v()
+#define tid (wave * 64 + lane_id_v())
+    const int G = gridDim.x, bx = blockIdx.x, vcu = (G % 8 == 0) ? (bx % 8) * (G / 8) + bx / 8 : bx;
+    unsigned char* ws = PA(ws);
+    unsigned* ctl = (unsigned*)(ws + WS_CTL);
+    for (int u = tid; u < (LDS_BYTES - LDSCTL_OFF) / 4; u += 512) ((LAS unsigned*)(lds + LDSCTL_OFF))[u] = 0u;
+    __syncthreads();
+    XcdBarrier bar = xcd_barrier_post(ctl + CW_BAR, MISC + 8);
+#define GRID_BAR() do { int wv_ = wave; asm volatile("" : "+s"(wv_)); xcd_barrier(bar, wv_); } while (0)
+#define WSL ({ unsigned char* w_ = PA(ws); asm volatile("" : "+s"(w_)); w_; })
+#define WB ((bf16*)(WSL + WS_W))
+#define HM ((bf16*)(WSL + WS_HM))
+#define KR ((bf16*)(WSL + WS_KR))
+#define IN ((bf16*)(WSL + WS_IN))
+#define QM ((bf16*)(WSL + WS_QM))
+#define KV ((bf16*)(WSL + WS_KV))
+#define HID ((bf16*)(WSL + WS_HID))
+#define Y ((bf16*)(WSL + WS_Y))
+#define P16 ((bf16*)(WSL + WS_P16))
+#define PP ((float*)(WSL + WS_PP))
+#define SSQ ((float*)(WSL + WS_SSQ))
+#define SSKV ((float*)(WSL + WS_SSKV))
+#define RT ((float*)(WSL + WS_ROPE))
+#define X ({ float* x_ = PA(out); asm volatile("" : "+s"(x_)); x_; })
+    const int gw = vcu * 8 + wave, NGW = G * 8, NT = G * 512;
+#define gt (bx * 512 + tid)
+
+    {
+        float* scr = (float*)(lds_raw + wave * 16384); bf16* const WB0 = WB; float* const RT0 = RT; float* const SS0 = SSQ; float* const X0 = X; bf16* const HM0 = HM;
+        constexpr int I_G = (D / 64) * (FF / 32), I_D = (FF / 64) * (D / 32), I_IN = (D / 64) * (2208 / 32), I_UQ = (QRANK / 64) * (NQ / 32), I_UKV = (KVRANK / 64) * (NKV / 32),
+                      I_O = (D / 64) * (D / 32), I_PP = (PLE / 64) * (D / 32);
+        constexpr int I_LAYER = 6 * I_G + I_IN + I_UQ + I_UKV + 2 * I_O + I_PP;
+        static_assert(I_G == I_D, "items");
+        for (int it = gw; it < DEPTH * I_LAYER; it += NGW) {
+            const int l = it / I_LAYER; int r = it % I_LAYER; bf16* wl = WB0 + (size_t)l * W_LAYER;
+            const size_t oFF = (size_t)l * D * FF;
+            if (r < I_G) { prep_item(PA(w1_gate) + oFF, D, FF, wl + WO_GU1, MAP_GATE, nullptr, scr, r, lane); continue; } r -= I_G;
+            if (r < I_G) { prep_item(PA(w1_up) + oFF, D, FF, wl + WO_GU1, MAP_UP, nullptr, scr, r, lane); continue; } r -= I_G;
+            if (r < I_D) { prep_item(PA(w1_down) + oFF, FF, D, wl + WO_D1, MAP_ID, nullptr, scr, r, lane); continue; } r -= I_D;
+            if (r < I_G) { prep_item(PA(w2_gate) + oFF, D, FF, wl + WO_GU2, MAP_GATE, nullptr, scr, r, lane); continue; } r -= I_G;
+            if (r < I_G) { prep_item(PA(w2_up) + oFF, D, FF, wl + WO_GU2, MAP_UP, nullptr, scr, r, lane); continue; } r -= I_G;
+            if (r < I_D) { prep_item(PA(w2_down) + oFF, FF, D, wl + WO_D2, MAP_ID, nullptr, scr, r, lane); continue; } r -= I_D;
+            if (r < I_IN) { prep_item(PA(w_in) + (size_t)l * D * 2208, D, 2208, wl + WO_IN, MAP_IN, nullptr, scr, r, lane); continue; } r -= I_IN;
+            if (r < I_UQ) { prep_item(PA(w_mla_uq) + (size_t)l * QRANK * NQ, QRANK, NQ, wl + WO_UQ, MAP_UQ, PA(g_mla_q) + l * QRANK, scr, r, lane); continue; } r -= I_UQ;
+            if (r < I_UKV) { prep_item(PA(w_mla_ukv) + (size_t)l * KVRANK * NKV, KVRANK, NKV, wl + WO_UKV, MAP_UKV, PA(g_mla_kv) + l * KVRANK, scr, r, lane); continue; } r -= I_UKV;
+            if (r < I_O) { prep_item(PA(w_out) + (size_t)l * D * D, D, D, wl + WO_OUT, MAP_ID, nullptr, scr, r, lane); continue; } r -= I_O;
+            if (r < I_O) { prep_item(PA(w_ple_gate) + (size_t)l * D * D, D, D, wl + WO_PG, MAP_ID, nullptr, scr, r, lane); continue; } r -= I_O;
+            prep_item(PA(w_ple_proj) + (size_t)l * PLE * D, PLE, D, wl + WO_PP, MAP_ID, nullptr, scr, r, lane);
         }
-    }
-    bf16* orow = HM + ((size_t)b * SEQ + t) * D + 64 * h;
-#pragma unroll
-    for (int d = 0; d < 64; ++d) orow[d] = (bf16)f2bf(o[d]);
-}
-__global__ void __launch_bounds__(256) k_mla_attn(const bf16* QM, const bf16* KV, const bf16* KR, bf16* HM) {
-    const int b = blockIdx.z, h = blockIdx.y, t = blockIdx.x * 256 + threadIdx.x;
-    const size_t r0 = (size_t)b * SEQ;
-    float q[96], o[64];
-    { const bf16* qr = QM + (r0 + t) * NQ; const float sc = 0.10206207261596575f;
-#pragma unroll
-      for (int d = 0; d < 64; ++d) { q[d] = bf2f(qr[64 * h + d]) * sc; o[d] = 0.f; }
-#pragma unroll
-      for (int d = 0; d < 16; ++d) { q[64 + d] = bf2f(qr[512 + 16 * h + d]) * sc; q[80 + d] = bf2f(qr[640 + 16 * h + d]) * sc; } }
-    const int tmax = __builtin_amdgcn_readfirstlane(blockIdx.x * 256 + (threadIdx.x | 63));
-    float m = -1e30f, l = 0.f;
-    for (int s = 0; s <= tmax; ++s) {
-        const bf16* kn = KV + (r0 + s) * NKV + 64 * h; const bf16* vr = KV + (r0 + s) * NKV + 512 + 64 * h; const bf16* kr = KR + (r0 + s) * 32;
-        float z = 0.f;
-#pragma unroll
-        for (int d = 0; d < 64; ++d) z += q[d] * bf2f(kn[d]);
-#pragma unroll
-        for (int d = 0; d < 32; ++d) z += q[64 + d] * bf2f(kr[d]);
-        if (s <= t) {
-            const float mn = fmaxf(m, z), al = __expf(m - mn), pw = __expf(z - mn);
-            l = l * al + pw; m = mn;
-#pragma unroll
-            for (int d = 0; d < 64; ++d) o[d] = o[d] * al + pw * bf2f(vr[d]);
+        for (int i = gt; i < DEPTH * 96 * (D / 8); i += NT) { const int l = i / (96 * (D / 8)), r = i % (96 * (D / 8)); *(u32x4*)(WB0 + (size_t)l * W_LAYER + WO_IN + (size_t)(1184 + r / (D / 8)) * D + (r % (D / 8)) * 8) = (u32x4){0u, 0u, 0u, 0u}; }
+        for (int i = gt; i < T * 16; i += NT) { const int t = i >> 4, j = i & 15; const double inv = pow(10000.0, -(double)j / 16.0); const double a = (double)PA(pos)[t] * inv; RT0[t * 32 + j] = (float)cos(a); RT0[t * 32 + 16 + j] = (float)sin(a); }
+        for (int i = gt; i < 4 * T; i += NT) SS0[i] = 0.f;
+        for (int m = gw; m < T; m += NGW) norm_row_first(PA(x) + (size_t)m * D, X0 + (size_t)m * D, HM0 + (size_t)m * D, PA(g_ffn1_pre), lane);
+    }
+    GRID_BAR();
+
+#define GEMM_PHASE(EpiT, Aptr, lda_, Bptr, ldb_, N_, K_, ...) do { pg8::Gemm g_{Aptr, Bptr, T, N_, K_, lda_, ldb_, 0}; int bx_ = bx; asm volatile("" : "+s"(bx_)); pg8::StaticOrder S_; S_.init(T, N_, G, bx_); EpiT E_{__VA_ARGS__}; \
+        int wv_ = wave; asm volatile("" : "+s"(wv_)); pg8::gemm_phase<EpiT, pg8::StaticOrder, true, true>(lds, g_, S_, E_, wv_); } while (0)
+#define NORM_PHASE(w_, gpost_, gnext_) do { const bf16* y_ = Y; float* xx_ = X; bf16* hm_ = HM; int lane_ = lane, gw_ = gw; asm volatile("" : "+v"(lane_), "+s"(gw_)); for (int m = gw_; m < T; m += NGW) norm_row_step(y_ + (size_t)m * D, xx_ + (size_t)m * D, hm_ + (size_t)m * D, w_, gpost_, gnext_, lane_); } while (0)
+
+#pragma unroll 1
+    for (int l = 0; l < DEPTH; ++l) {
+#define wl (WB + (size_t)l * W_LAYER)
+        GEMM_PHASE(pg8::EpiGU, HM, D, wl + WO_GU1, D, NGU, D, HID, FF, 0);
+        GRID_BAR();
+        GEMM_PHASE(pg8::EpiStore<0>, HID, FF, wl + WO_D1, FF, D, FF, Y, nullptr, nullptr, nullptr, nullptr, D, 0.f);
+        GRID_BAR();
+        NORM_PHASE(0.5f, PA(g_ffn1_post) + l * D, PA(g_mix_pre) + l * D);
+        GRID_BAR();
+        GEMM_PHASE(pg8::EpiStore<1>, HM, D, wl + WO_IN, D, NIN, D, IN, SSQ + l * T, SSKV + l * T, nullptr, nullptr, NIN, 0.f);
+        GRID_BAR();
+        {
+            const float* wconv = PA(w_conv) + l * 3 * 256; const bf16* const in_ = IN; const float* const rt_ = RT; bf16* const kr_ = KR; bf16* const hm_ = HM; int gt_ = gt; asm volatile("" : "+v"(gt_));
+            for (int i = gt_; i < T * 16; i += NT) { const int t = i >> 4, j = i & 15; const float c = rt_[t * 32 + j], s = rt_[t * 32 + 16 + j];
+                const float x1 = bf2f(in_[(size_t)t * NIN + IN_KR + j]), x2 = bf2f(in_[(size_t)t * NIN + IN_KR + 16 + j]);
+                kr_[t * 32 + j] = (bf16)f2bf(x1 * c - x2 * s); kr_[t * 32 + 16 + j] = (bf16)f2bf(x2 * c + x1 * s); }
+            for (int i = gt_; i < T * 256; i += NT) { const int t = i >> 8, c = i & 255, tt = t % SEQ; const bf16* r = in_ + (size_t)t * NIN; float acc = 0.f;
+#pragma unroll
+                for (int j = 0; j < 3; ++j) { const int dt = 2 - j; if (tt - dt >= 0) { const bf16* rr = r - (size_t)dt * NIN; acc += wconv[j * 256 + c] * (bf2f(rr[IN_CVC + c]) * bf2f(rr[IN_CVH + c])); } }
+                hm_[(size_t)t * D + 768 + c] = (bf16)f2bf(bf2f(r[IN_CVB + c]) * acc); }
+            GEMM_PHASE(pg8::EpiStore<2>, IN + IN_CQ, NIN, wl + WO_UQ, QRANK, NQ, QRANK, QM, nullptr, nullptr, SSQ + l * T, RT, NQ, (float)QRANK);
+            GEMM_PHASE(pg8::EpiStore<3>, IN + IN_CKV, NIN, wl + WO_UKV, KVRANK, NKV, KVRANK, KV, nullptr, nullptr, SSKV + l * T, nullptr, NKV, (float)KVRANK);
         }
-    }
-    const float il = 1.f / l;
-    bf16* orow = HM + (r0 + t) * D + 256 + 64 * h;
-#pragma unroll
-    for (int d = 0; d < 64; ++d) orow[d] = (bf16)f2bf(o[d] * il);
-}
-
-template <int MODE> static void gemm(hipStream_t st, const bf16* A, int lda, const bf16* Bt, int ldb, int N, int K, void* C, int ldc, const float* aux, float auxdim) {
-    GArgs g{A, lda, Bt, ldb, K, C, ldc, aux, auxdim};
-    dim3 grid(MODE == 1 ? (N / 256) * 4 : N / 64, T / 64);
-    hipLaunchKernelGGL(k_gemm<MODE>, grid, dim3(256), 0, st, g);
+        GRID_BAR();
+        {
+            const att::AttnP AP{IN, QM, KV, KR, HM};
+            for (;;) {
+                if (tid == 0) { unsigned* c_ = (unsigned*)WSL; MISC[0] = xb_add(c_ + CW_ATT + 64 * l, 1u); }
+                __syncthreads();
+                const int u = (int)MISC[0];
+                __syncthreads();
+                if (u >= att::N_ATT_UNITS) break;
+                { int wv_ = wave; asm volatile("" : "+s"(wv_)); att::attn_run_unit(lds, AP, u, wv_); }
+            }
+        }
+        GRID_BAR();
+        GEMM_PHASE(pg8::EpiStore<0>, HM, D, wl + WO_OUT, D, D, D, Y, nullptr, nullptr, nullptr, nullptr, D, 0.f);
+        GRID_BAR();
+        NORM_PHASE(1.0f, PA(g_mix_post) + l * D, PA(g_ffn2_pre) + l * D);
+        GRID_BAR();
+        GEMM_PHASE(pg8::EpiGU, HM, D, wl + WO_GU2, D, NGU, D, HID, FF, 0);
+        GRID_BAR();
+        GEMM_PHASE(pg8::EpiStore<0>, HID, FF, wl + WO_D2, FF, D, FF, Y, nullptr, nullptr, nullptr, nullptr, D, 0.f);
+        GRID_BAR();
+        NORM_PHASE(0.5f, PA(g_ffn2_post) + l * D, PA(g_ple_pre) + l * D);
+        { const float* p = PA(p) + (size_t)l * T * PLE; bf16* const p16_ = P16; int gt_ = gt; asm volatile("" : "+v"(gt_));
+          for (int i = gt_; i < T * PLE / 4; i += NT) { const f32x4 v = *(const f32x4*)(p + 4 * (size_t)i); u32x2 o; o.x = pk2(v.x, v.y); o.y = pk2(v.z, v.w); *(u32x2*)(p16_ + 4 * (size_t)i) = o; } }
+        GRID_BAR();
+        GEMM_PHASE(pg8::EpiPle<true>, P16, PLE, wl + WO_PP, PLE, D, PLE, PP, nullptr, D, 0);
+        GEMM_PHASE(pg8::EpiPle<false>, HM, D, wl + WO_PG, D, D, D, PP, Y, D, 0);
+        GRID_BAR();
+        NORM_PHASE(1.0f, PA(g_ple_post) + l * D, (const float*)(l + 1 < DEPTH ? PA(g_ffn1_pre) + (l + 1) * D : nullptr));
+        if (l + 1 < DEPTH) GRID_BAR();
+    }
 }
 
 extern "C" void kernel_launch(void* const* d_in, const int* in_sizes, int n_in, void* d_out, int out_size, void* d_ws, size_t ws_size, hipStream_t stream) {
-    if (n_in != 26 || out_size != T * D || ws_size < WS_END) { fprintf(stderr, "kernel_launch: unexpected shapes n_in %d out %d ws %zu\n", n_in, out_size, ws_size); return; }
+    static int grid = 0;
+    if (grid == 0) {
+        if (n_in != 26 || out_size != T * D || ws_size < WS_END) { fprintf(stderr, "kernel_launch: unexpected shapes n_in %d out %d ws %zu\n", n_in, out_size, ws_size); grid = -1; return; }
+        int dev = 0, cus = 0, per_cu = 0;
+        if (hipGetDevice(&dev) != hipSuccess || hipDeviceGetAttribute(&cus, hipDeviceAttributeMultiprocessorCount, dev) != hipSuccess) { grid = -1; return; }
+        if (hipFuncSetAttribute((const void*)mega_fwd, hipFuncAttributeMaxDynamicSharedMemorySize, LDS_BYTES) != hipSuccess) { fprintf(stderr, "kernel_launch: hipFuncSetAttribute failed\n"); grid = -1; return; }
+        if (hipOccupancyMaxActiveBlocksPerMultiprocessor(&per_cu, (const void*)mega_fwd, 512, LDS_BYTES) != hipSuccess || per_cu < 1) { fprintf(stderr, "kernel_launch: occupancy query says %d\n", per_cu); per_cu = 1; }
+        (void)hipGetLastError();
+        grid = cus;
+    }
+    if (grid < 0) return;
+    if (hipMemsetAsync((char*)d_ws + WS_CTL, 0, CTL_ZERO_BYTES, stream) != hipSuccess) { fprintf(stderr, "kernel_launch: memset failed\n"); return; }
     Ptrs P{};
     P.x = (const float*)d_in[0]; P.p = (const float*)d_in[1]; P.pos = (const int*)d_in[2];
     const float** f = &P.g_ffn1_pre; for (int i = 0; i < 23; ++i) f[i] = (const float*)d_in[3 + i];
     P.out = (float*)d_out; P.ws = (unsigned char*)d_ws;
-    unsigned char* ws = P.ws;
-    bf16* WB = (bf16*)(ws + WS_W); bf16* HM = (bf16*)(ws + WS_HM); bf16* KR = (bf16*)(ws + WS_KR); bf16* IN = (bf16*)(ws + WS_IN); bf16* QM = (bf16*)(ws + WS_QM);
-    bf16* KV = (bf16*)(ws + WS_KV); bf16* HID = (bf16*)(ws + WS_HID); bf16* Y = (bf16*)(ws + WS_Y); bf16* P16 = (bf16*)(ws + WS_P16); float* PP = (float*)(ws + WS_PP);
-    float* SSQ = (float*)(ws + WS_SSQ); float* SSKV = (float*)(ws + WS_SSKV); float* RT = (float*)(ws + WS_ROPE); float* X = P.out;
-    hipLaunchKernelGGL(k_prep, dim3(1024), dim3(256), 0, stream, P);
-    for (int l = 0; l < DEPTH; ++l) {
-        bf16* wl = WB + (size_t)l * W_LAYER;
-        pgemm(stream, HM, D, wl + WO_GU1, D, NGU, D, pg8::EpiGU{HID, FF, 0});
-        pgemm(stream, HID, FF, wl + WO_D1, FF, D, FF, pg8::EpiStore<0>{Y, nullptr, nullptr, nullptr, nullptr, D, 0.f});
-        hipLaunchKernelGGL(k_norm_step, dim3(1024), dim3(256), 0, stream, Y, X, HM, 0.5f, P.g_ffn1_post + l * D, P.g_mix_pre + l * D);
-        pgemm(stream, HM, D, wl + WO_IN, D, NIN, D, pg8::EpiStore<1>{IN, SSQ + l * T, SSKV + l * T, nullptr, nullptr, NIN, 0.f});
-        hipLaunchKernelGGL(k_mix_elem, dim3(1024), dim3(256), 0, stream, IN, RT, P.w_conv + l * 3 * 256, KR, HM);
-        pgemm(stream, IN + IN_CQ, NIN, wl + WO_UQ, QRANK, NQ, QRANK, pg8::EpiStore<2>{QM, nullptr, nullptr, SSQ + l * T, RT, NQ, (float)QRANK});
-        pgemm(stream, IN + IN_CKV, NIN, wl + WO_UKV, KVRANK, NKV, KVRANK, pg8::EpiStore<3>{KV, nullptr, nullptr, SSKV + l * T, nullptr, NKV, (float)KVRANK});
-        { static bool once = false; if (!once) { once = true; (void)hipFuncSetAttribute((const void*)k_attn, hipFuncAttributeMaxDynamicSharedMemorySize, att::ATT_LDS); }
-          att::AttnP AP{IN, QM, KV, KR, HM}; hipLaunchKernelGGL(k_attn, dim3(att::N_ATT_UNITS), dim3(512), att::ATT_LDS, stream, AP); }
-        pgemm(stream, HM, D, wl + WO_OUT, D, D, D, pg8::EpiStore<0>{Y, nullptr, nullptr, nullptr, nullptr, D, 0.f});
-        hipLaunchKernelGGL(k_norm_step, dim3(1024), dim3(256), 0, stream, Y, X, HM, 1.0f, P.g_mix_post + l * D, P.g_ffn2_pre + l * D);
-        pgemm(stream, HM, D, wl + WO_GU2, D, NGU, D, pg8::EpiGU{HID, FF, 0});
-        pgemm(stream, HID, FF, wl + WO_D2, FF, D, FF, pg8::EpiStore<0>{Y, nullptr, nullptr, nullptr, nullptr, D, 0.f});
-        hipLaunchKernelGGL(k_norm_step, dim3(1024), dim3(256), 0, stream, Y, X, HM, 0.5f, P.g_ffn2_post + l * D, P.g_ple_pre + l * D);
-        hipLaunchKernelGGL(k_cvt_p, dim3(1024), dim3(256), 0, stream, P.p + (size_t)l * T * PLE, P16);
-        pgemm(stream, P16, PLE, wl + WO_PP, PLE, D, PLE, pg8::EpiPle<true>{PP, nullptr, D, 0});
-        pgemm(stream, HM, D, wl + WO_PG, D, D, D, pg8::EpiPle<false>{PP, Y, D, 0});
-        hipLaunchKernelGGL(k_norm_step, dim3(1024), dim3(256), 0, stream, Y, X, HM, 1.0f, P.g_ple_post + l * D, (const float*)(l + 1 < DEPTH ? P.g_ffn1_pre + (l + 1) * D : nullptr));
-    }
-}
+    void* args[] = {&P};
+    hipError_t e = hipLaunchCooperativeKernel((const void*)mega_fwd, dim3(grid), dim3(512), args, LDS_BYTES, stream);
+    if (e != hipSuccess) fprintf(stderr, "kernel_launch: cooperative launch failed: %s (grid %d)\n", hipGetErrorString(e), grid);
+}
```

New measurement: 2.161 ms. +7.9%, slower.
